# Optimization experiments

Hardware: AMD Instinct MI355X
Metric: run time of the kernel (lower is better)

Reference implementation:

```python
"""Two consecutive layers of a causal hybrid decoder trunk.

Each layer applies, in order:
  1. macaron half-step SwiGLU FFN (sandwich RMSNorm, residual weight 1/2)
  2. parallel token mixing on one normalised input: one combined input
     projection whose columns are partitioned among
       A) gated DeltaNet (short causal conv on q/k/v, chunked delta rule),
       B) native sparse attention (compressed / top-k selected / sliding window),
       C) gated linear attention (low-rank forget gate, chunked),
     and per-channel sigmoid merge gates; each branch is projected to D_MODEL,
     the branches are merged by their gates, then one output projection
     (sandwich RMSNorm around the whole sub-layer)
  3. macaron half-step SwiGLU FFN (sandwich RMSNorm, residual weight 1/2)
A single T5 relative-position bias table (32 buckets x NSA heads) is shared by
both layers and added to the logits of all three softmax branches of NSA.

Inputs: x (BATCH, SEQ, D_MODEL) float32; per-layer parameters stacked on a
leading DEPTH axis; rel_bias (32, NSA_HEADS).
Output: (BATCH, SEQ, D_MODEL).
"""
import math
import numpy as np
import jax
import jax.numpy as jnp
from jax import lax

D_MODEL = 1024
BATCH = 2
SEQ = 8192
DEPTH = 2

NORM_EPS = 1e-6
D_FF = 2816
FFN_RES_SCALE = 0.5

REL_BUCKETS = 32
REL_MAX_DIST = 128

GDN_HEADS = 4
GDN_DK = 128
GDN_DV = 128
GDN_CONV = 4
GDN_CHUNK = 64

NSA_HEADS = 8
NSA_GROUPS = 2
NSA_DK = 96
NSA_DV = 64
CMP_LEN = 32
CMP_STRIDE = 16
CMP_HIDDEN = 256
SEL_LEN = 64
SEL_TOPK = 16
WINDOW = 512
Q_BLOCK = 128

GLA_HEADS = 4
GLA_DK = 64
GLA_DV = 128
GLA_RANK = 16
GLA_TAU = 16
GLA_CHUNK = 16

N_BRANCH = 3
MASK_VALUE = -1e30

IN_COLUMNS = (
    ('gdn_q', GDN_HEADS * GDN_DK),
    ('gdn_k', GDN_HEADS * GDN_DK),
    ('gdn_v', GDN_HEADS * GDN_DV),
    ('gdn_z', GDN_HEADS * GDN_DV),
    ('gdn_b', GDN_HEADS),
    ('gdn_a', GDN_HEADS),
    ('nsa_q', NSA_HEADS * NSA_DK),
    ('nsa_kv_cmp', NSA_GROUPS * (NSA_DK + NSA_DV)),
    ('nsa_kv_sel', NSA_GROUPS * (NSA_DK + NSA_DV)),
    ('nsa_kv_win', NSA_GROUPS * (NSA_DK + NSA_DV)),
    ('nsa_gate', 3 * NSA_HEADS),
    ('gla_q', GLA_HEADS * GLA_DK),
    ('gla_k', GLA_HEADS * GLA_DK),
    ('gla_v', GLA_HEADS * GLA_DV),
    ('gla_r', GLA_HEADS * GLA_DV),
    ('gla_a', GLA_RANK),
    ('merge_gate', N_BRANCH * D_MODEL),
)
D_IN = sum(width for _, width in IN_COLUMNS)


def rms_norm(x, w, eps=NORM_EPS):
    xf = x.astype(jnp.float32)
    y = xf * lax.rsqrt(jnp.mean(xf * xf, axis=-1, keepdims=True) + eps)
    return (y * w.astype(jnp.float32)).astype(x.dtype)


def l2_normalize(t, eps=1e-6):
    t = t.astype(jnp.float32)
    return t * lax.rsqrt(jnp.sum(t * t, axis=-1, keepdims=True) + eps)


def swiglu(h, w_gate_up, w_down):
    g, u = jnp.split(h @ w_gate_up, 2, axis=-1)
    return (jax.nn.silu(g) * u) @ w_down


def macaron_ffn(x, norm_pre, w_gate_up, w_down, norm_post):
    y = swiglu(rms_norm(x, norm_pre), w_gate_up, w_down)
    return x + FFN_RES_SCALE * rms_norm(y, norm_post)


def split_columns(p):
    out = {}
    off = 0
    for name, width in IN_COLUMNS:
        out[name] = p[..., off:off + width]
        off += width
    return out


def rel_bucket(dist):
    """Causal T5 bucket of (query pos - key pos); negative distances clamp to 0."""
    n = jnp.maximum(dist, 0)
    max_exact = REL_BUCKETS // 2
    nf = jnp.maximum(n, 1).astype(jnp.float32)
    large = max_exact + (jnp.log(nf / max_exact) / math.log(REL_MAX_DIST / max_exact)
                         * (REL_BUCKETS - max_exact)).astype(jnp.int32)
    large = jnp.minimum(large, REL_BUCKETS - 1)
    return jnp.where(n < max_exact, n, large)


def causal_depthwise_conv(x, w):
    k_width, ch = w.shape
    return lax.conv_general_dilated(
        x, w[:, None, :].astype(x.dtype), window_strides=(1,),
        padding=[(k_width - 1, 0)], dimension_numbers=('NWC', 'WIO', 'NWC'),
        feature_group_count=ch)


def gated_deltanet(q, k, v, z, b, a, conv_w, a_log, dt_bias, norm_w):
    """Gated delta rule S_t = a_t (I - beta_t k_t k_t^T) S_{t-1} + beta_t k_t v_t^T, o_t = S_t^T q_t."""
    B, S, _ = q.shape
    H, dk, dv, C = GDN_HEADS, GDN_DK, GDN_DV, GDN_CHUNK
    N = S // C
    f32 = jnp.float32
    qkv = jax.nn.silu(causal_depthwise_conv(jnp.concatenate([q, k, v], axis=-1), conv_w))
    q, k, v = jnp.split(qkv, [H * dk, 2 * H * dk], axis=-1)
    q = l2_normalize(q.reshape(B, S, H, dk)) * dk ** -0.5
    k = l2_normalize(k.reshape(B, S, H, dk))
    v = v.reshape(B, S, H, dv)
    beta = jax.nn.sigmoid(b.astype(f32))
    g = -jnp.exp(a_log.astype(f32)) * jax.nn.softplus(a.astype(f32) + dt_bias.astype(f32))

    def chunk(t):
        return t.reshape(B, N, C, H, -1).transpose(0, 3, 1, 2, 4).astype(f32)

    qc, kc, vc = chunk(q), chunk(k), chunk(v)
    gc = jnp.cumsum(chunk(g[..., None])[..., 0], axis=-1)
    bc = chunk(beta[..., None])[..., 0]
    lower = jnp.tril(jnp.ones((C, C), bool))
    decay = jnp.exp(jnp.where(lower, gc[..., :, None] - gc[..., None, :], -jnp.inf))
    eye = jnp.eye(C, dtype=f32)
    kb = kc * bc[..., None]
    lmat = jnp.einsum('bhnid,bhnjd->bhnij', kb, kc) * decay * (1.0 - eye)
    rhs = jnp.concatenate([vc * bc[..., None], kb * jnp.exp(gc)[..., None]], axis=-1)
    sol = lax.linalg.triangular_solve(lmat + eye, rhs, left_side=True, lower=True)
    u, w = sol[..., :dv], sol[..., dv:]
    attn = jnp.einsum('bhnid,bhnjd->bhnij', qc, kc) * decay
    q_dec = qc * jnp.exp(gc)[..., None]
    k_dec = kc * jnp.exp(gc[..., -1:] - gc)[..., None]
    c_dec = jnp.exp(gc[..., -1])

    def step(state, xs):
        attn_n, u_n, w_n, q_n, k_n, d_n = xs
        v_new = u_n - jnp.einsum('bhcd,bhde->bhce', w_n, state)
        o = jnp.einsum('bhcd,bhde->bhce', q_n, state) + jnp.einsum('bhij,bhje->bhie', attn_n, v_new)
        state = state * d_n[..., None, None] + jnp.einsum('bhcd,bhce->bhde', k_n, v_new)
        return state, o

    xs = tuple(jnp.moveaxis(t, 2, 0) for t in (attn, u, w, q_dec, k_dec, c_dec))
    _, o = lax.scan(step, jnp.zeros((B, H, dk, dv), f32), xs)
    o = jnp.moveaxis(o, 0, 2).transpose(0, 2, 3, 1, 4).reshape(B, S, H, dv)
    o = rms_norm(o, norm_w) * jax.nn.silu(z.reshape(B, S, H, dv).astype(f32))
    return o.reshape(B, S, H * dv)


def compress_blocks(t, pe, w1, w2):
    """(B, S, G, d) -> (B, N_CMP, G, d): MLP over overlapping blocks (length CMP_LEN, stride CMP_STRIDE) with intra-block position embedding."""
    B, S, G, d = t.shape
    n_seg = S // CMP_STRIDE
    r = CMP_LEN // CMP_STRIDE
    n_cmp = n_seg - r + 1
    seg = t.reshape(B, n_seg, CMP_STRIDE, G, d)
    blocks = jnp.concatenate([seg[:, j:j + n_cmp] for j in range(r)], axis=2)
    blocks = blocks + pe[None, None, :, None, :]
    flat = blocks.transpose(0, 1, 3, 2, 4).reshape(B, n_cmp, G, CMP_LEN * d)
    return jax.nn.gelu(flat @ w1) @ w2


def native_sparse_attention(q, kv_cmp, kv_sel, kv_win, gate_logits, rel_bias,
                            pe_k, w1_k, w2_k, pe_v, w1_v, w2_v):
    B, S, _ = q.shape
    G, HPG = NSA_GROUPS, NSA_HEADS // NSA_GROUPS
    dk, dv = NSA_DK, NSA_DV
    f32 = jnp.float32
    n_q = S // Q_BLOCK
    n_cmp = (S - CMP_LEN) // CMP_STRIDE + 1
    n_sel = S // SEL_LEN
    k_top = min(SEL_TOPK, n_sel)
    scale = dk ** -0.5

    def split_kv(kv):
        kv = kv.reshape(B, S, G, dk + dv)
        return kv[..., :dk], kv[..., dk:]

    k_c, v_c = split_kv(kv_cmp)
    k_s, v_s = split_kv(kv_sel)
    k_w, v_w = split_kv(kv_win)
    k_cmp = compress_blocks(k_c, pe_k, w1_k, w2_k)
    v_cmp = compress_blocks(v_c, pe_v, w1_v, w2_v)
    k_blk = k_s.reshape(B, n_sel, SEL_LEN, G, dk).transpose(0, 3, 1, 2, 4)
    v_blk = v_s.reshape(B, n_sel, SEL_LEN, G, dv).transpose(0, 3, 1, 2, 4)
    pad = ((0, 0), (WINDOW, 0), (0, 0), (0, 0))
    k_wp, v_wp = jnp.pad(k_w, pad), jnp.pad(v_w, pad)

    cmp_end = jnp.arange(n_cmp) * CMP_STRIDE + CMP_LEN - 1
    c_start = np.arange(n_cmp) * CMP_STRIDE
    s_start = np.arange(n_sel) * SEL_LEN
    overlap = jnp.asarray(((c_start[:, None] < s_start[None, :] + SEL_LEN)
                           & (c_start[:, None] + CMP_LEN > s_start[None, :])).astype(np.float32))
    tbl = rel_bias.astype(f32)
    tbl_g = tbl.reshape(REL_BUCKETS, G, HPG).transpose(1, 0, 2)
    bi = jnp.arange(B)[:, None, None, None]
    gi = jnp.arange(G)[None, None, :, None]
    sel_ids = jnp.arange(n_sel)
    kw_off = jnp.arange(WINDOW + Q_BLOCK) - WINDOW

    def head_bias(dist):
        bias = tbl[rel_bucket(dist)]
        return bias.reshape(dist.shape[0], dist.shape[1], G, HPG).transpose(2, 3, 0, 1)

    def block(args):
        i, qb, gb = args
        q0 = i * Q_BLOCK
        t = q0 + jnp.arange(Q_BLOCK)
        dist_c = t[:, None] - cmp_end[None, :]
        valid_c = dist_c >= 0
        s_c = jnp.einsum('bghqd,bngd->bghqn', qb, k_cmp).astype(f32) * scale + head_bias(dist_c)
        p_c = jax.nn.softmax(jnp.where(valid_c, s_c, MASK_VALUE), axis=-1)
        p_c = p_c * jnp.any(valid_c, axis=-1)[:, None]
        o_c = jnp.einsum('bghqn,bngd->bqghd', p_c.astype(v_cmp.dtype), v_cmp)
        imp = jnp.einsum('bghqn,ns->bqgs', p_c, overlap)
        blk_t = (t // SEL_LEN)[:, None]
        forced = (sel_ids == 0) | (sel_ids == blk_t) | (sel_ids == blk_t - 1)
        future = sel_ids > blk_t
        imp = jnp.where(forced[:, None, :], jnp.inf, jnp.where(future[:, None, :], -jnp.inf, imp))
        _, sel = lax.top_k(imp, k_top)
        k_g = k_blk[bi, gi, sel].reshape(B, Q_BLOCK, G, k_top * SEL_LEN, dk)
        v_g = v_blk[bi, gi, sel].reshape(B, Q_BLOCK, G, k_top * SEL_LEN, dv)
        pos = (sel[..., None] * SEL_LEN + jnp.arange(SEL_LEN)).reshape(B, Q_BLOCK, G, k_top * SEL_LEN)
        dist_s = t[None, :, None, None] - pos
        bias_s = tbl_g[gi, rel_bucket(dist_s)].transpose(0, 2, 4, 1, 3)
        s_s = jnp.einsum('bghqd,bqgsd->bghqs', qb, k_g).astype(f32) * scale + bias_s
        valid_s = (dist_s >= 0).transpose(0, 2, 1, 3)[:, :, None]
        p_s = jax.nn.softmax(jnp.where(valid_s, s_s, MASK_VALUE), axis=-1)
        o_s = jnp.einsum('bghqs,bqgsd->bqghd', p_s.astype(v_g.dtype), v_g)
        k_wb = lax.dynamic_slice_in_dim(k_wp, q0, WINDOW + Q_BLOCK, axis=1)
        v_wb = lax.dynamic_slice_in_dim(v_wp, q0, WINDOW + Q_BLOCK, axis=1)
        kpos = q0 + kw_off
        dist_w = t[:, None] - kpos[None, :]
        valid_w = (dist_w >= 0) & (dist_w < WINDOW) & (kpos[None, :] >= 0)
        s_w = jnp.einsum('bghqd,bkgd->bghqk', qb, k_wb).astype(f32) * scale + head_bias(dist_w)
        p_w = jax.nn.softmax(jnp.where(valid_w, s_w, MASK_VALUE), axis=-1)
        o_w = jnp.einsum('bghqk,bkgd->bqghd', p_w.astype(v_wb.dtype), v_wb)
        gb = gb.reshape(B, Q_BLOCK, G, HPG, 3)
        o = gb[..., 0:1] * o_c + gb[..., 1:2] * o_s + gb[..., 2:3] * o_w
        return o.reshape(B, Q_BLOCK, NSA_HEADS * dv)

    qb = q.reshape(B, n_q, Q_BLOCK, G, HPG, dk).transpose(1, 0, 3, 4, 2, 5)
    gates = jax.nn.sigmoid(gate_logits.astype(f32)).reshape(B, S, NSA_HEADS, 3)
    gb = gates.reshape(B, n_q, Q_BLOCK, NSA_HEADS, 3).transpose(1, 0, 2, 3, 4)
    out = lax.map(block, (jnp.arange(n_q), qb, gb))
    return out.transpose(1, 0, 2, 3).reshape(B, S, NSA_HEADS * dv)


def gated_linear_attention(q, k, v, r, a_low, gate_w, gate_b, norm_w):
    """GLA: S_t = diag(alpha_t) S_{t-1} + k_t^T v_t, o_t = q_t S_t, alpha = sigmoid(x W1 W2 + b)^(1/tau)."""
    B, S, _ = q.shape
    H, dk, dv, C = GLA_HEADS, GLA_DK, GLA_DV, GLA_CHUNK
    N = S // C
    f32 = jnp.float32
    log_a = jax.nn.log_sigmoid((a_low @ gate_w + gate_b).astype(f32)) / GLA_TAU

    def chunk(t, d):
        return t.reshape(B, N, C, H, d).transpose(0, 3, 1, 2, 4).astype(f32)

    qc = chunk(q, dk) * dk ** -0.5
    kc = chunk(k, dk)
    vc = chunk(v, dv)
    bc = jnp.cumsum(chunk(log_a, dk), axis=-2)
    lower = jnp.tril(jnp.ones((C, C), bool))[..., None]
    dec = jnp.exp(jnp.where(lower, bc[..., :, None, :] - bc[..., None, :, :], -jnp.inf))
    attn = jnp.einsum('bhnid,bhnjd,bhnijd->bhnij', qc, kc, dec)
    o_intra = jnp.einsum('bhnij,bhnje->bhnie', attn, vc)
    q_dec = qc * jnp.exp(bc)
    k_dec = kc * jnp.exp(bc[..., -1:, :] - bc)
    c_dec = jnp.exp(bc[..., -1, :])

    def step(state, xs):
        q_n, k_n, v_n, d_n = xs
        o = jnp.einsum('bhcd,bhde->bhce', q_n, state)
        state = state * d_n[..., None] + jnp.einsum('bhcd,bhce->bhde', k_n, v_n)
        return state, o

    xs = tuple(jnp.moveaxis(t, 2, 0) for t in (q_dec, k_dec, vc, c_dec))
    _, o_inter = lax.scan(step, jnp.zeros((B, H, dk, dv), f32), xs)
    o = jnp.moveaxis(o_inter, 0, 2) + o_intra
    o = o.transpose(0, 2, 3, 1, 4).reshape(B, S, H, dv)
    o = rms_norm(o, norm_w) * jax.nn.silu(r.reshape(B, S, H, dv).astype(f32))
    return o.reshape(B, S, H * dv)


def token_mixing(h, rel_bias, w_in, gdn_conv_w, gdn_a_log, gdn_dt_bias, gdn_norm_w,
                 nsa_pe_k, nsa_cmp_k_w1, nsa_cmp_k_w2, nsa_pe_v, nsa_cmp_v_w1, nsa_cmp_v_w2,
                 gla_gate_w, gla_gate_b, gla_norm_w,
                 w_branch_gdn, w_branch_nsa, w_branch_gla, w_out):
    B, S, D = h.shape
    p = split_columns(h @ w_in)
    o_a = gated_deltanet(p['gdn_q'], p['gdn_k'], p['gdn_v'], p['gdn_z'], p['gdn_b'], p['gdn_a'],
                         gdn_conv_w, gdn_a_log, gdn_dt_bias, gdn_norm_w).astype(h.dtype)
    o_b = native_sparse_attention(p['nsa_q'], p['nsa_kv_cmp'], p['nsa_kv_sel'], p['nsa_kv_win'],
                                  p['nsa_gate'], rel_bias, nsa_pe_k, nsa_cmp_k_w1, nsa_cmp_k_w2,
                                  nsa_pe_v, nsa_cmp_v_w1, nsa_cmp_v_w2).astype(h.dtype)
    o_c = gated_linear_attention(p['gla_q'], p['gla_k'], p['gla_v'], p['gla_r'], p['gla_a'],
                                 gla_gate_w, gla_gate_b, gla_norm_w).astype(h.dtype)
    gates = jax.nn.sigmoid(p['merge_gate'].astype(jnp.float32)).astype(h.dtype).reshape(B, S, N_BRANCH, D)
    merged = (gates[:, :, 0] * (o_a @ w_branch_gdn)
              + gates[:, :, 1] * (o_b @ w_branch_nsa)
              + gates[:, :, 2] * (o_c @ w_branch_gla))
    return merged @ w_out


def setup_inputs(seed: int = 0) -> dict:
    key = jax.random.key(seed)
    keys = iter(jax.random.split(key, 40))
    f32 = jnp.float32
    L = DEPTH

    def dense(shape, fan_in):
        return jax.random.normal(next(keys), shape, f32) * fan_in ** -0.5

    def gain(shape):
        return 1.0 + 0.05 * jax.random.normal(next(keys), shape, f32)

    x = jax.random.normal(next(keys), (BATCH, SEQ, D_MODEL), f32)
    rel_bias = 0.2 * jax.random.normal(next(keys), (REL_BUCKETS, NSA_HEADS), f32)
    gdn_a_log = jnp.log(jax.random.uniform(next(keys), (L, GDN_HEADS), f32, minval=1.0, maxval=16.0))
    dt = jnp.exp(jax.random.uniform(next(keys), (L, GDN_HEADS), f32,
                                    minval=math.log(1e-3), maxval=math.log(1e-1)))
    gdn_dt_bias = dt + jnp.log(-jnp.expm1(-dt))
    return {
        "x": x,
        "rel_bias": rel_bias,
        "ffn1_norm_pre": gain((L, D_MODEL)),
        "ffn1_w_gate_up": dense((L, D_MODEL, 2 * D_FF), D_MODEL),
        "ffn1_w_down": dense((L, D_FF, D_MODEL), D_FF),
        "ffn1_norm_post": gain((L, D_MODEL)),
        "mix_norm_pre": gain((L, D_MODEL)),
        "w_in": dense((L, D_MODEL, D_IN), D_MODEL),
        "gdn_conv_w": dense((L, GDN_CONV, GDN_HEADS * (2 * GDN_DK + GDN_DV)), GDN_CONV),
        "gdn_a_log": gdn_a_log,
        "gdn_dt_bias": gdn_dt_bias,
        "gdn_norm_w": gain((L, GDN_DV)),
        "nsa_pe_k": dense((L, CMP_LEN, NSA_DK), NSA_DK),
        "nsa_cmp_k_w1": dense((L, CMP_LEN * NSA_DK, CMP_HIDDEN), CMP_LEN * NSA_DK),
        "nsa_cmp_k_w2": dense((L, CMP_HIDDEN, NSA_DK), CMP_HIDDEN),
        "nsa_pe_v": dense((L, CMP_LEN, NSA_DV), NSA_DV),
        "nsa_cmp_v_w1": dense((L, CMP_LEN * NSA_DV, CMP_HIDDEN), CMP_LEN * NSA_DV),
        "nsa_cmp_v_w2": dense((L, CMP_HIDDEN, NSA_DV), CMP_HIDDEN),
        "gla_gate_w": dense((L, GLA_RANK, GLA_HEADS * GLA_DK), GLA_RANK),
        "gla_gate_b": 0.1 * jax.random.normal(next(keys), (L, GLA_HEADS * GLA_DK), f32),
        "gla_norm_w": gain((L, GLA_DV)),
        "w_branch_gdn": dense((L, GDN_HEADS * GDN_DV, D_MODEL), GDN_HEADS * GDN_DV),
        "w_branch_nsa": dense((L, NSA_HEADS * NSA_DV, D_MODEL), NSA_HEADS * NSA_DV),
        "w_branch_gla": dense((L, GLA_HEADS * GLA_DV, D_MODEL), GLA_HEADS * GLA_DV),
        "w_out": dense((L, D_MODEL, D_MODEL), D_MODEL),
        "mix_norm_post": gain((L, D_MODEL)),
        "ffn2_norm_pre": gain((L, D_MODEL)),
        "ffn2_w_gate_up": dense((L, D_MODEL, 2 * D_FF), D_MODEL),
        "ffn2_w_down": dense((L, D_FF, D_MODEL), D_FF),
        "ffn2_norm_post": gain((L, D_MODEL)),
    }


def reference(x, rel_bias,
              ffn1_norm_pre, ffn1_w_gate_up, ffn1_w_down, ffn1_norm_post,
              mix_norm_pre, w_in, gdn_conv_w, gdn_a_log, gdn_dt_bias, gdn_norm_w,
              nsa_pe_k, nsa_cmp_k_w1, nsa_cmp_k_w2, nsa_pe_v, nsa_cmp_v_w1, nsa_cmp_v_w2,
              gla_gate_w, gla_gate_b, gla_norm_w,
              w_branch_gdn, w_branch_nsa, w_branch_gla, w_out, mix_norm_post,
              ffn2_norm_pre, ffn2_w_gate_up, ffn2_w_down, ffn2_norm_post):
    for l in range(DEPTH):
        x = macaron_ffn(x, ffn1_norm_pre[l], ffn1_w_gate_up[l], ffn1_w_down[l], ffn1_norm_post[l])
        y = token_mixing(rms_norm(x, mix_norm_pre[l]), rel_bias, w_in[l],
                         gdn_conv_w[l], gdn_a_log[l], gdn_dt_bias[l], gdn_norm_w[l],
                         nsa_pe_k[l], nsa_cmp_k_w1[l], nsa_cmp_k_w2[l],
                         nsa_pe_v[l], nsa_cmp_v_w1[l], nsa_cmp_v_w2[l],
                         gla_gate_w[l], gla_gate_b[l], gla_norm_w[l],
                         w_branch_gdn[l], w_branch_nsa[l], w_branch_gla[l], w_out[l])
        x = x + rms_norm(y, mix_norm_post[l])
        x = macaron_ffn(x, ffn2_norm_pre[l], ffn2_w_gate_up[l], ffn2_w_down[l], ffn2_norm_post[l])
    return x
```

## Files before the change

### kernel.hip

```cpp
#include <hip/hip_runtime.h>
#include <cstdio>
#include <cstdint>
#ifndef MK_ONE_LAUNCH
#define MK_ONE_LAUNCH 1
#endif
namespace pg8 {
#define PG8_LAS __attribute__((address_space(3)))
typedef unsigned short bf16_t;
typedef short bf16x8 __attribute__((ext_vector_type(8)));
typedef float f32x4 __attribute__((ext_vector_type(4)));
typedef unsigned u32x4 __attribute__((ext_vector_type(4)));
typedef unsigned u32x2 __attribute__((ext_vector_type(2)));
constexpr int BM = 256, BK = 64, HALF = 128, HTB = HALF * BK * 2  , STAGE_BYTES = 8 * HTB, NXCD = 8, WGM = 8;

__host__ __device__ __forceinline__ int lds_byte(int r, int c) { const int st = (r >> 4) * 2 + (c >> 5), rr = r & 15, cc = c & 31, ob = rr * 64 + cc * 2; return st * 1024 + (ob ^ (((ob >> 9) & 1) << 5)); }
__host__ __device__ __forceinline__ void stage_rc(int b, int& R, int& C) { const int st = b / 1024, sb = b % 1024, swz = sb ^ (((sb >> 9) & 1) << 5); R = (st >> 1) * 16 + swz / 64; C = (st & 1) * 32 + (swz % 64) / 2; }
__host__ __device__ __forceinline__ int perm32(int rho) { const int n = rho >> 4, i = rho & 15; return 8 * (i >> 2) + 4 * n + (i & 3); }

struct Unit { int pm, pn; };
struct Gemm { const bf16_t* A; const bf16_t* Bt; int M, N, K, lda, ldb; };

struct StaticOrder {
    int nM, nN, nwg, G, c;
    __host__ __device__ void init(int M, int N, int G_, int c_) { nM = M / BM; nN = N / BM; nwg = nM * nN; G = G_; c = c_; }
    __host__ __device__ bool next(int i, Unit& u) const {
        const long L = (long)i * G + c; if (L >= nwg) return false;
        int wgid = (int)L; { const int q = nwg / NXCD, r = nwg % NXCD, xcd = wgid % NXCD, off = wgid / NXCD; wgid = (xcd < r ? xcd * (q + 1) : r * (q + 1) + (xcd - r) * q) + off; }
        const int nig = WGM * nN, gid = wgid / nig, fm = gid * WGM, gsz = (nM - fm) < WGM ? (nM - fm) : WGM;
        u.pm = fm + ((wgid % nig) % gsz); u.pn = (wgid % nig) / gsz; return true;
    }
    __device__ __forceinline__ void a_ready(const Unit&) const {}
    __device__ __forceinline__ void done(const Unit&) const {}
};

struct OneTile { int pm, pn; __device__ __forceinline__ bool next(int i, Unit& u) const { if (i) return false; u.pm = pm; u.pn = pn; return true; }
    __device__ __forceinline__ void a_ready(const Unit&) const {} __device__ __forceinline__ void done(const Unit&) const {} };
__device__ __forceinline__ unsigned cvt_pk_bf16(float lo, float hi) { unsigned r; asm volatile("v_cvt_pk_bf16_f32 %0, %1, %2" : "=v"(r) : "v"(lo), "v"(hi)); return r; }
__device__ __forceinline__ float bflo(unsigned w) { return __uint_as_float(w << 16); }
__device__ __forceinline__ float bfhi(unsigned w) { return __uint_as_float(w & 0xffff0000u); }
__device__ __forceinline__ float sigmoid_f(float x) { return __builtin_amdgcn_rcpf(1.f + __expf(-x)); }

struct EpiSwiglu {
    static constexpr bool PERM = true, AFTER_DRAIN = false;
    bf16_t* H; int ldh;
    __device__ __forceinline__ void operator()(const f32x4 (&acc)[2][2][4][2], const Unit& u, int wr, int wc, int fr, int fq) const {
        const int row0 = u.pm * BM + wr * 64 + fr, j0 = u.pn * HALF + wc * 32 + 8 * fq;
#pragma unroll
        for (int ai = 0; ai < 2; ++ai)
#pragma unroll
            for (int m = 0; m < 4; ++m) {
                bf16_t* p = H + (size_t)(row0 + ai * HALF + m * 16) * ldh + j0;
                float h[8];
#pragma unroll
                for (int n = 0; n < 2; ++n)
#pragma unroll
                    for (int i = 0; i < 4; ++i) { const float g = acc[ai][0][m][n][i], uu = acc[ai][1][m][n][i]; h[n * 4 + i] = g * sigmoid_f(g) * uu; }
                u32x4 w; w.x = cvt_pk_bf16(h[0], h[1]); w.y = cvt_pk_bf16(h[2], h[3]); w.z = cvt_pk_bf16(h[4], h[5]); w.w = cvt_pk_bf16(h[6], h[7]);
                *(u32x4*)p = w;
                asm volatile("" ::: "memory");
            }
    }
};
struct EpiGelu {
    static constexpr bool PERM = false, AFTER_DRAIN = false;
    bf16_t* Hd; const float* bias;
    __device__ __forceinline__ void operator()(const f32x4 (&acc)[2][2][4][2], const Unit& u, int wr, int wc, int fr, int fq) const {
        const int row0 = u.pm * BM + wr * 64 + fr, col0 = wc * 32 + 4 * fq;
#pragma unroll
        for (int bj = 0; bj < 2; ++bj)
#pragma unroll
            for (int n = 0; n < 2; ++n) { const int c = col0 + bj * HALF + n * 16; const f32x4 bv = *(const f32x4*)(bias + c);
#pragma unroll
                for (int ai = 0; ai < 2; ++ai)
#pragma unroll
                    for (int m = 0; m < 4; ++m) { f32x4 v = acc[ai][bj][m][n] + bv;
#pragma unroll
                        for (int i = 0; i < 4; ++i) { const float x = v[i]; const float u2 = 1.5957691216057308f * (x + 0.044715f * x * x * x); v[i] = x * (1.f - __builtin_amdgcn_rcpf(1.f + __expf(u2))); }
                        u32x2 w; w.x = cvt_pk_bf16(v[0], v[1]); w.y = cvt_pk_bf16(v[2], v[3]);
                        *(u32x2*)(Hd + (size_t)(row0 + ai * HALF + m * 16) * 256 + c) = w; asm volatile("" ::: "memory"); } }
    }
};
struct EpiF32 {
    static constexpr bool PERM = false, AFTER_DRAIN = false;
    float* Y; int ldc;
    __device__ __forceinline__ void operator()(const f32x4 (&acc)[2][2][4][2], const Unit& u, int wr, int wc, int fr, int fq) const {
        const int row0 = u.pm * BM + wr * 64 + fr, col0 = u.pn * BM + wc * 32 + 4 * fq;
#pragma unroll
        for (int ai = 0; ai < 2; ++ai)
#pragma unroll
            for (int m = 0; m < 4; ++m) { float* p = Y + (size_t)(row0 + ai * HALF + m * 16) * ldc + col0;
#pragma unroll
                for (int bj = 0; bj < 2; ++bj)
#pragma unroll
                    for (int n = 0; n < 2; ++n) *(f32x4*)(p + bj * HALF + n * 16) = acc[ai][bj][m][n]; }
    }
};
struct EpiWin {
    static constexpr bool PERM = true, AFTER_DRAIN = false;
    bf16_t* PA; float* SM; bf16_t* G; bf16_t* KCF; bf16_t* VCF;
    __device__ __forceinline__ void operator()(const f32x4 (&acc)[2][2][4][2], const Unit& u, int wr, int wc, int fr, int fq) const {
        const int row0 = u.pm * BM + wr * 64 + fr, cw = wc * 32 + 8 * fq;
        const bool gate = u.pn >= 21;
#pragma unroll
        for (int ai = 0; ai < 2; ++ai)
#pragma unroll
            for (int m = 0; m < 4; ++m) { const size_t row = (size_t)(row0 + ai * HALF + m * 16);
#pragma unroll
                for (int bj = 0; bj < 2; ++bj) {
                    f32x4 v0 = acc[ai][bj][m][0], v1 = acc[ai][bj][m][1];
                    if (gate) {
#pragma unroll
                        for (int i = 0; i < 4; ++i) { v0[i] = sigmoid_f(v0[i]); v1[i] = sigmoid_f(v1[i]); }
                    }
                    u32x4 w; w.x = cvt_pk_bf16(v0[0], v0[1]); w.y = cvt_pk_bf16(v0[2], v0[3]); w.z = cvt_pk_bf16(v1[0], v1[1]); w.w = cvt_pk_bf16(v1[2], v1[3]);
                    if (gate) *(u32x4*)(G + row * 3072 + (u.pn - 21) * BM + bj * HALF + cw) = w;
                    else {
                        const int col = u.pn * BM + bj * HALF + cw;
                        *(u32x4*)(PA + row * 5376 + col) = w;
                        if (col >= 5312) { float* s = SM + row * 64 + (col - 5312); *(f32x4*)s = v0; *(f32x4*)(s + 4) = v1; }
                        if (col >= 2816 && col < 3136) { const int off = col - 2816, gg = off >= 160, c = off - gg * 160;
                            if (c < 96) *(u32x4*)(KCF + ((size_t)gg * 8192 + row) * 96 + c) = w; else *(u32x4*)(VCF + ((size_t)gg * 8192 + row) * 64 + (c - 96)) = w; }
                    }
                    asm volatile("" ::: "memory");
                }
            }
    }
};
struct EpiMerge {
    static constexpr bool PERM = false, AFTER_DRAIN = false;
    const bf16_t* G; float* RMW; bf16_t* MG; int STEP;
    __device__ __forceinline__ void operator()(const f32x4 (&acc)[2][2][4][2], const Unit& u, int wr, int wc, int fr, int fq) const {
        const int row0 = u.pm * BM + wr * 64 + fr, col0 = u.pn * BM + wc * 32 + 4 * fq;
#pragma unroll
        for (int ai = 0; ai < 2; ++ai)
#pragma unroll
            for (int m = 0; m < 4; ++m) { const size_t row = (size_t)(row0 + ai * HALF + m * 16);
#pragma unroll
                for (int bj = 0; bj < 2; ++bj)
#pragma unroll
                    for (int n = 0; n < 2; ++n) { const int c = col0 + bj * HALF + n * 16;
                        const u32x2 gw = *(const u32x2*)(G + row * 3072 + c);
                        f32x4 v = acc[ai][bj][m][n]; v[0] *= bflo(gw.x); v[1] *= bfhi(gw.x); v[2] *= bflo(gw.y); v[3] *= bfhi(gw.y);
                        float* r = RMW + row * 1024 + c;
                        if (STEP == 0) *(f32x4*)r = v;
                        else if (STEP == 1) *(f32x4*)r = *(const f32x4*)r + v;
                        else { v = *(const f32x4*)r + v; u32x2 w; w.x = cvt_pk_bf16(v[0], v[1]); w.y = cvt_pk_bf16(v[2], v[3]); *(u32x2*)(MG + row * 1024 + c) = w; }
                    }
            }
    }
};

template <class Epi, class Sched, bool ALIGN_EPI = false, bool SP2 = false>
__device__ __forceinline__ void gemm_phase(PG8_LAS unsigned char* lds, const Gemm g, const Sched& S, const Epi& E) {
    int tid_ = threadIdx.x; asm volatile("" : "+v"(tid_));
    const int tid = tid_, wid = __builtin_amdgcn_readfirstlane(tid >> 6), lane = tid & 63, wr = wid >> 2, wc = wid & 3, fr = lane & 15, fq = lane >> 4;
    const int K = g.K, nt = K / BK, lda = g.lda, ldb = g.ldb;
    unsigned voffA[2], voffB[2];
#pragma unroll
    for (int i = 0; i < 2; ++i) { int R, C; stage_rc(tid * 16 + i * 8192, R, C); const int Rb = Epi::PERM ? ((R & ~31) + perm32(R & 31)) : R;
        voffA[i] = (unsigned)(R * lda + C) * 2u; voffB[i] = (unsigned)(Rb * ldb + C) * 2u; }
    const size_t kstep = (size_t)(BK * 2);
    const size_t hstepA = (size_t)HALF * lda * 2, tstepA = 2 * hstepA;
    const size_t hstep = (size_t)HALF * ldb * 2;
    const size_t tstep = 2 * hstep;
    const unsigned ldsw = (unsigned)wid * 1024u;
    const int aoff = lds_byte(wr * 64 + fr, fq * 8), boff = lds_byte(wc * 32 + fr, fq * 8);
#define PG8_SA(b, h) (((b) * 2 + (h)) * HTB)
#define PG8_SB(b, h) ((4 + (b) * 2 + (h)) * HTB)
#define PG8_STAGE(bufoff, gbase, voff) do { _Pragma("unroll") for (int _i = 0; _i < 2; ++_i) \
        __builtin_amdgcn_global_load_lds((const unsigned*)((const char*)(gbase) + (voff)[_i]), (PG8_LAS unsigned*)(lds + (bufoff) + ldsw + _i * 8192), 16, 0, 0); } while (0)
#define PG8_LDA(dst, b, h) do { _Pragma("unroll") for (int m = 0; m < 4; ++m) _Pragma("unroll") for (int k = 0; k < 2; ++k) dst[m][k] = *(const PG8_LAS bf16x8*)(lds + PG8_SA(b, h) + aoff + m * 2048 + k * 1024); } while (0)
#define PG8_LDB(dst, b, h) do { _Pragma("unroll") for (int n = 0; n < 2; ++n) _Pragma("unroll") for (int k = 0; k < 2; ++k) dst[n][k] = *(const PG8_LAS bf16x8*)(lds + PG8_SB(b, h) + boff + n * 2048 + k * 1024); } while (0)
#define PG8_MMA(ai, bj, At, Bt) do { __builtin_amdgcn_s_setprio(1); _Pragma("unroll") for (int m = 0; m < 4; ++m) _Pragma("unroll") for (int n = 0; n < 2; ++n) _Pragma("unroll") for (int k = 0; k < 2; ++k) \
        acc[ai][bj][m][n] = __builtin_amdgcn_mfma_f32_16x16x32_bf16(Bt[n][k], At[m][k], acc[ai][bj][m][n], 0, 0, 0); __builtin_amdgcn_s_setprio(0); } while (0)
#define PG8_WAIT_V(n) asm volatile("s_waitcnt vmcnt(" #n ")" ::: "memory")
#define PG8_WAIT_L(n) asm volatile("s_waitcnt lgkmcnt(" #n ")" ::: "memory")
#define PG8_BAR __builtin_amdgcn_s_barrier()
#define PG8_SCHED __builtin_amdgcn_sched_barrier(0)
    Unit cur, nxt; int ui = 0;
    if (!S.next(0, cur)) return;
    f32x4 acc[2][2][4][2];
#pragma unroll
    for (int a = 0; a < 2; ++a)
#pragma unroll
        for (int b = 0; b < 2; ++b)
#pragma unroll
            for (int m = 0; m < 4; ++m)
#pragma unroll
                for (int n = 0; n < 2; ++n) acc[a][b][m][n] = (f32x4){0.f, 0.f, 0.f, 0.f};
    bf16x8 At[4][2], B0[2][2], B1[2][2];
    const char* cA = (const char*)g.A + (size_t)cur.pm * tstepA; const char* cB = (const char*)g.Bt + (size_t)cur.pn * tstep;
    S.a_ready(cur);
    if constexpr (SP2) {
        PG8_STAGE(PG8_SB(0, 0), cB, voffB); PG8_STAGE(PG8_SB(0, 1), cB + hstep, voffB); PG8_STAGE(PG8_SA(0, 0), cA, voffA); PG8_STAGE(PG8_SA(0, 1), cA + hstepA, voffA);
        if (wr == 1) PG8_BAR;
        PG8_WAIT_V(2); PG8_BAR;
        PG8_STAGE(PG8_SB(1, 0), cB + kstep, voffB); PG8_STAGE(PG8_SA(1, 0), cA + kstep, voffA); PG8_STAGE(PG8_SB(1, 1), cB + hstep + kstep, voffB);
        PG8_WAIT_V(6); PG8_BAR;
    } else {
        PG8_STAGE(PG8_SB(0, 0), cB, voffB); PG8_STAGE(PG8_SA(0, 0), cA, voffA); PG8_STAGE(PG8_SB(0, 1), cB + hstep, voffB); PG8_STAGE(PG8_SA(0, 1), cA + hstepA, voffA);
        if (wr == 1) PG8_BAR;
        PG8_WAIT_V(4); PG8_BAR;
        PG8_STAGE(PG8_SB(1, 0), cB + kstep, voffB); PG8_STAGE(PG8_SA(1, 0), cA + kstep, voffA); PG8_STAGE(PG8_SB(1, 1), cB + hstep + kstep, voffB);
        PG8_WAIT_V(6); PG8_BAR;
    }
    for (;;) {
        const bool has_next = S.next(ui + 1, nxt);
        const char* nA = has_next ? (const char*)g.A + (size_t)nxt.pm * tstepA : cA; const char* nB = has_next ? (const char*)g.Bt + (size_t)nxt.pn * tstep : cB;
        for (int t = 0; t < nt; t += 2) {
            const bool last = (t == nt - 2);
            const char* a1 = cA + (size_t)(t + 1) * kstep;
            const char* a2 = last ? nA : cA + (size_t)(t + 2) * kstep; const char* b2 = last ? nB : cB + (size_t)(t + 2) * kstep;
            const char* a3 = a2 + kstep; const char* b3 = b2 + kstep;
            if (last && has_next) S.a_ready(nxt);
            if constexpr (SP2) {
            PG8_LDB(B0, 0, 0); PG8_LDB(B1, 0, 1); PG8_SCHED; PG8_LDA(At, 0, 0); PG8_STAGE(PG8_SA(1, 1), a1 + hstepA, voffA);
            PG8_WAIT_V(8); PG8_WAIT_L(0); PG8_BAR; PG8_MMA(0, 0, At, B0); PG8_MMA(0, 1, At, B1); PG8_BAR; PG8_SCHED;
            PG8_LDA(At, 0, 1); PG8_STAGE(PG8_SB(0, 0), b2, voffB); PG8_STAGE(PG8_SB(0, 1), b2 + hstep, voffB); PG8_STAGE(PG8_SA(0, 0), a2, voffA);
            PG8_WAIT_V(8); PG8_WAIT_L(0); PG8_BAR; PG8_MMA(1, 0, At, B0); PG8_MMA(1, 1, At, B1); PG8_BAR; PG8_SCHED;
            PG8_LDB(B0, 1, 0); PG8_LDB(B1, 1, 1); PG8_SCHED; PG8_LDA(At, 1, 0); PG8_STAGE(PG8_SA(0, 1), a2 + hstepA, voffA);
            PG8_WAIT_V(8); PG8_WAIT_L(0); PG8_BAR; PG8_MMA(0, 0, At, B0); PG8_MMA(0, 1, At, B1); PG8_BAR; PG8_SCHED;
            PG8_LDA(At, 1, 1); PG8_STAGE(PG8_SB(1, 0), b3, voffB); PG8_STAGE(PG8_SB(1, 1), b3 + hstep, voffB); PG8_STAGE(PG8_SA(1, 0), a3, voffA);
            PG8_WAIT_V(8); PG8_WAIT_L(0); PG8_BAR; PG8_MMA(1, 0, At, B0); PG8_MMA(1, 1, At, B1); PG8_BAR; PG8_SCHED;
            } else {
            PG8_LDB(B0, 0, 0); PG8_SCHED; PG8_LDA(At, 0, 0); PG8_STAGE(PG8_SA(1, 1), a1 + hstepA, voffA);
            PG8_WAIT_L(8); PG8_BAR; PG8_WAIT_L(0); PG8_MMA(0, 0, At, B0); PG8_BAR; PG8_SCHED;
            PG8_LDB(B1, 0, 1); PG8_STAGE(PG8_SB(0, 0), b2, voffB);
            PG8_BAR; PG8_WAIT_L(0); PG8_MMA(0, 1, At, B1); PG8_BAR;
            PG8_LDA(At, 0, 1); PG8_STAGE(PG8_SA(0, 0), a2, voffA);
            PG8_BAR; PG8_WAIT_L(0); PG8_MMA(1, 0, At, B0); PG8_BAR; PG8_SCHED;
            PG8_STAGE(PG8_SB(0, 1), b2 + hstep, voffB);
            PG8_WAIT_V(6); PG8_BAR; PG8_MMA(1, 1, At, B1); PG8_BAR;
            PG8_LDB(B0, 1, 0); PG8_SCHED; PG8_LDA(At, 1, 0); PG8_STAGE(PG8_SA(0, 1), a2 + hstepA, voffA);
            PG8_WAIT_L(8); PG8_BAR; PG8_WAIT_L(0); PG8_MMA(0, 0, At, B0); PG8_BAR; PG8_SCHED;
            PG8_LDB(B1, 1, 1); PG8_STAGE(PG8_SB(1, 0), b3, voffB);
            PG8_BAR; PG8_WAIT_L(0); PG8_MMA(0, 1, At, B1); PG8_BAR;
            PG8_LDA(At, 1, 1); PG8_STAGE(PG8_SA(1, 0), a3, voffA);
            PG8_BAR; PG8_WAIT_L(0); PG8_MMA(1, 0, At, B0); PG8_BAR; PG8_SCHED;
            PG8_STAGE(PG8_SB(1, 1), b3 + hstep, voffB);
            PG8_WAIT_V(6); PG8_BAR; PG8_MMA(1, 1, At, B1); PG8_BAR;
            }
        }
        if constexpr (ALIGN_EPI) { if (wr == 0) PG8_BAR; }
        if constexpr (!Epi::AFTER_DRAIN) { E(acc, cur, wr, wc, fr, fq); S.done(cur); }
        if (!has_next) break;
#pragma unroll
        for (int a = 0; a < 2; ++a)
#pragma unroll
            for (int b = 0; b < 2; ++b)
#pragma unroll
                for (int m = 0; m < 4; ++m)
#pragma unroll
                    for (int n = 0; n < 2; ++n) acc[a][b][m][n] = (f32x4){0.f, 0.f, 0.f, 0.f};
        cur = nxt; cA = nA; cB = nB; ++ui;
        if constexpr (ALIGN_EPI) { if (wr == 1) PG8_BAR; }
    }
    PG8_WAIT_V(0);
    if constexpr (!ALIGN_EPI) { if (wr == 0) PG8_BAR; }
    PG8_BAR;
    if constexpr (Epi::AFTER_DRAIN) { E.fused(acc, cur, wr, wc, fr, fq, lds, wid, lane); S.done(cur); }
#undef PG8_SA
#undef PG8_SB
#undef PG8_STAGE
#undef PG8_LDA
#undef PG8_LDB
#undef PG8_MMA
#undef PG8_WAIT_V
#undef PG8_WAIT_L
#undef PG8_BAR
#undef PG8_SCHED
}
}

constexpr int NWAVES = 8, NTHR = 512;
constexpr int NBATCH = 2, SEQ = 8192, MTOK = NBATCH * SEQ, DM = 1024, DFF = 2816, DIN_SRC = 8432, NIN = 8448, NPA = 5376, NMG = 3072, DEPTH = 2;
constexpr float NORM_EPS = 1e-6f;
constexpr int PA_GQ = 0, PA_GK = 512, PA_GV = 1024, PA_GZ = 1536, PA_NQ = 2048, PA_KC = 2816, PA_KS = 3136, PA_KW = 3456, PA_LQ = 3776, PA_LK = 4032, PA_LV = 4288, PA_LR = 4800, PA_SM = 5312;
constexpr size_t MiB = 1u << 20;
constexpr size_t WS_CTL = 0, CTL_ZERO_BYTES = 1 * MiB;
constexpr size_t WS_WGU = 1 * MiB, WS_WD = 12 * MiB, WS_WIN = WS_WD + 5632 * 1024, WS_WB = WS_WIN + (size_t)NIN * DM * 2, WS_WO = WS_WB + 3 * MiB;
constexpr size_t WS_XN = 40 * MiB, WS_A = 72 * MiB, WS_G = 160 * MiB, WS_O = 208 * MiB, WS_QKV = 232 * MiB, WS_SM = 290 * MiB, WS_GATES = 258 * MiB, WS_ORAW = 259 * MiB, WS_VTS = 270 * MiB, WS_VTW = 272 * MiB, WS_KCMP = 275 * MiB, WS_KCL = WS_KCMP + 256 * 1024, WS_VCT = WS_KCMP + 512 * 1024, WS_END = 276 * MiB;
constexpr size_t WS_H = WS_A, WS_Y = WS_G;
constexpr size_t WS_RMW = WS_A, WS_MG = WS_A + 32 * MiB, WS_YB = WS_A + 48 * MiB;
static_assert(WS_WO + 2 * MiB <= WS_XN && WS_Y + 64 * MiB <= WS_QKV && WS_YB + 32 * MiB <= WS_G, "ws map");
constexpr int CW_BAR = 4096, CW_Q = 8192;
constexpr int RING_BYTES = 131072, LDSCTL_OFF = RING_BYTES, MISC_OFF = LDSCTL_OFF + 320, BTAB_OFF = RING_BYTES + 1024, RELB_OFF = RING_BYTES + 1536, LDS_BYTES = 147456;

#define GAS __attribute__((address_space(1)))
#define LAS __attribute__((address_space(3)))
typedef unsigned short bf16;
typedef unsigned v4u __attribute__((ext_vector_type(4)));
typedef unsigned v2u __attribute__((ext_vector_type(2)));
typedef float f32x4 __attribute__((ext_vector_type(4)));
#define LDS_WAIT() asm volatile("s_waitcnt lgkmcnt(0)" ::: "memory")
typedef float f32x2_t __attribute__((ext_vector_type(2))); typedef __bf16 bf16x2_t __attribute__((ext_vector_type(2)));
__device__ __forceinline__ unsigned pk2(float lo, float hi) { f32x2_t v = {lo, hi}; bf16x2_t r = __builtin_convertvector(v, bf16x2_t); return __builtin_bit_cast(unsigned, r); }
__device__ __forceinline__ unsigned f2bf(float f) { return pk2(f, 0.f) & 0xffffu; }
__device__ __forceinline__ float bf2f(bf16 h) { return __uint_as_float((unsigned)h << 16); }
__device__ __forceinline__ float bflo(unsigned w) { return __uint_as_float(w << 16); }
__device__ __forceinline__ float bfhi(unsigned w) { return __uint_as_float(w & 0xffff0000u); }
__device__ __forceinline__ float wave_sum(float v) {
#pragma unroll
    for (int o = 1; o < 64; o <<= 1) v += __shfl_xor(v, o);
    return v;
}
__device__ __forceinline__ float wave_max(float v) {
#pragma unroll
    for (int o = 1; o < 64; o <<= 1) v = fmaxf(v, __shfl_xor(v, o));
    return v;
}
__device__ __forceinline__ float sigmoidf_(float x) { return 1.f / (1.f + expf(-x)); }
__device__ __forceinline__ float siluf_(float x) { return x / (1.f + expf(-x)); }
__device__ __forceinline__ float softplusf_(float x) { return x > 20.f ? x : log1pf(expf(x)); }
__device__ __forceinline__ float logsigmoidf_(float x) { return fminf(x, 0.f) - log1pf(expf(-fabsf(x))); }
__device__ __forceinline__ float gelu_tanhf_(float x) { return 0.5f * x * (1.f + tanhf(0.7978845608028654f * (x + 0.044715f * x * x * x))); }

#define XB_TMO      128
#define XB_XCNT(j)  (256  + 64 * (j))
#define XB_XSUB(j)  (1280 + 64 * (j))
#define XB_XGEN(j)  (2304 + 64 * (j))
#define XB_TOP      3328
#define XB_TOPGEN   3392
#define XCD_BAR_WORDS 3456
#define XB_SPIN_CAP (1u << 22)
__device__ __forceinline__ unsigned xb_ld(unsigned* p)              { return __hip_atomic_load(p, __ATOMIC_RELAXED, __HIP_MEMORY_SCOPE_AGENT); }
__device__ __forceinline__ unsigned xb_add(unsigned* p, unsigned v) { return __hip_atomic_fetch_add(p, v, __ATOMIC_RELAXED, __HIP_MEMORY_SCOPE_AGENT); }
__device__ __forceinline__ unsigned xb_xcc_id() { return (unsigned)__builtin_amdgcn_s_getreg((3 << 11) | 20) & 0xFu; }
#define XB_SPIN(cond, bar) do { unsigned _sp = 0; while (cond) { __builtin_amdgcn_s_sleep(1); \
    if ((++_sp & 255u) == 0u) { if (xb_ld(&(bar)[XB_TMO])) break; if (_sp > XB_SPIN_CAP) { atomicAdd(&(bar)[XB_TMO], 1u); break; } } } } while (0)
struct XcdBarrier { unsigned* bar; unsigned x; volatile LAS unsigned* st; };
__device__ __forceinline__ XcdBarrier xcd_barrier_post(unsigned* bar, volatile LAS unsigned* st) {
    XcdBarrier b; b.bar = bar; b.x = xb_xcc_id(); b.st = st;
    if (threadIdx.x == 0) (void)xb_add(&bar[XB_XCNT(b.x)], 1u);
    return b;
}
__device__ __forceinline__ void xcd_barrier_complete(unsigned* bar, unsigned x, unsigned& nloc, unsigned& nx) {
    const unsigned G = gridDim.x * gridDim.y * gridDim.z;
    unsigned sum, cnt, mine, sp = 0u;
    for (;;) {
        sum = 0u; cnt = 0u; mine = 0u;
#pragma unroll
        for (unsigned j = 0; j < 16; ++j) { const unsigned c = xb_ld(&bar[XB_XCNT(j)]); sum += c; cnt += (c > 0u) ? 1u : 0u; mine = (j == x) ? c : mine; }
        if (sum == G) break;
        __builtin_amdgcn_s_sleep(1);
        if ((++sp & 255u) == 0u) { if (xb_ld(&bar[XB_TMO])) break; if (sp > XB_SPIN_CAP) { atomicAdd(&bar[XB_TMO], 1u); break; } }
    }
    nloc = mine > 0u ? mine : 1u; nx = cnt > 0u ? cnt : 1u;
}
__device__ __forceinline__ void xcd_barrier(const XcdBarrier& b) {
    asm volatile("s_waitcnt vmcnt(0)" ::: "memory");
    __syncthreads();
    if (threadIdx.x == 0) {
        unsigned* bar = b.bar;
        __builtin_amdgcn_s_waitcnt(0);
        unsigned nloc = b.st[0], nx = b.st[1];
        if (nloc == 0u) { xcd_barrier_complete(bar, b.x, nloc, nx); b.st[0] = nloc; b.st[1] = nx; }
        const unsigned old = xb_add(&bar[XB_XSUB(b.x)], 1u);
        const unsigned gen = old / nloc;
        if (old + 1u == (gen + 1u) * nloc) {
            __builtin_amdgcn_fence(__ATOMIC_RELEASE, "agent");
            asm volatile("s_waitcnt vmcnt(0)" ::: "memory");
            const unsigned og = xb_add(&bar[XB_TOP], 1u);
            const unsigned tg = og / nx;
            if (og + 1u == (tg + 1u) * nx) xb_add(&bar[XB_TOPGEN], 1u);
            else XB_SPIN(xb_ld(&bar[XB_TOPGEN]) == tg, bar);
            __builtin_amdgcn_fence(__ATOMIC_ACQUIRE, "agent");
            xb_add(&bar[XB_XGEN(b.x)], 1u);
            asm volatile("s_waitcnt vmcnt(0)" ::: "memory");
        } else {
            XB_SPIN(xb_ld(&bar[XB_XGEN(b.x)]) == gen, bar);
            __builtin_amdgcn_fence(__ATOMIC_ACQUIRE, "agent");
            asm volatile("s_waitcnt vmcnt(0)" ::: "memory");
        }
    }
    __syncthreads();
}

constexpr int MAXPH = 128;
struct Args { const float* in[30]; float* out; unsigned char* ws; int ph_lo, ph_hi; unsigned short prog[MAXPH]; };
enum { I_X = 0, I_RELB, I_F1PRE, I_F1GU, I_F1D, I_F1POST, I_MPRE, I_WIN, I_CONVW, I_ALOG, I_DTB, I_GDNNW, I_PEK, I_W1K, I_W2K, I_PEV, I_W1V, I_W2V, I_GGW, I_GGB, I_GLANW, I_WBG, I_WBN, I_WBL, I_WOUT, I_MPOST, I_F2PRE, I_F2GU, I_F2D, I_F2POST };

template <class RowMap>
__device__ __forceinline__ void transpose_item(const float* W, int K, int N, bf16* WT, LAS float* scr, int item, int lane, const RowMap& rm) {
    const int nblk = (N + 31) / 32, kb = item / nblk, nb = item % nblk, k0 = 64 * kb, n0 = 32 * nb;
    const bool okc = (n0 + (lane & 31)) < N;
#pragma unroll 8
    for (int i = 0; i < 32; ++i) { const int kk = 2 * i + (lane >> 5); scr[kk * 33 + (lane & 31)] = okc ? W[(size_t)(k0 + kk) * N + n0 + (lane & 31)] : 0.f; }
    LDS_WAIT(); asm volatile("" ::: "memory");
    const int c = lane & 7;
#pragma unroll
    for (int j = 0; j < 4; ++j) { const int n = (lane >> 3) + 8 * j; const LAS float* s = scr + (8 * c) * 33 + n;
        v4u o; o.x = pk2(s[0 * 33], s[1 * 33]); o.y = pk2(s[2 * 33], s[3 * 33]); o.z = pk2(s[4 * 33], s[5 * 33]); o.w = pk2(s[6 * 33], s[7 * 33]);
        if (n0 + n < N) *(v4u*)(WT + (size_t)rm(n0 + n) * K + k0 + 8 * c) = o; }
    LDS_WAIT(); asm volatile("" ::: "memory");
}
struct MapId { __device__ __forceinline__ int operator()(int n) const { return n; } };
struct MapGU { __device__ __forceinline__ int operator()(int n) const { const int u = n >= DFF, j = u ? n - DFF : n; return 256 * (j >> 7) + 128 * u + (j & 127); } };
struct MapWin { __device__ __forceinline__ int operator()(int c) const {
    if (c < 2048) return c;
    if (c < 2056) return PA_SM + (c - 2048);
    if (c < 2824) return PA_NQ + (c - 2056);
    if (c < 3784) return PA_KC + (c - 2824);
    if (c < 3808) return PA_SM + 8 + (c - 3784);
    if (c < 5344) return PA_LQ + (c - 3808);
    if (c < 5360) return PA_SM + 32 + (c - 5344);
    return NPA + (c - 5360); } };

__device__ __forceinline__ void row_pass(const float* xin, const float* y, const float* wpost, float scale, float* xout, const float* wnext, bf16* xn, int lane) {
    f32x4 v[4];
#pragma unroll
    for (int j = 0; j < 4; ++j) v[j] = ((const f32x4*)xin)[lane + 64 * j];
    if (y) {
        f32x4 yv[4]; float s = 0.f;
#pragma unroll
        for (int j = 0; j < 4; ++j) { yv[j] = ((const f32x4*)y)[lane + 64 * j]; s += (yv[j].x * yv[j].x + yv[j].y * yv[j].y) + (yv[j].z * yv[j].z + yv[j].w * yv[j].w); }
        const float r = scale / sqrtf(wave_sum(s) * (1.f / DM) + NORM_EPS);
#pragma unroll
        for (int j = 0; j < 4; ++j) { const f32x4 w = ((const f32x4*)wpost)[lane + 64 * j]; v[j] = v[j] + yv[j] * w * r; }
    }
    if (xout) {
#pragma unroll
        for (int j = 0; j < 4; ++j) ((f32x4*)xout)[lane + 64 * j] = v[j];
    }
    if (xn) {
        float s = 0.f;
#pragma unroll
        for (int j = 0; j < 4; ++j) s += (v[j].x * v[j].x + v[j].y * v[j].y) + (v[j].z * v[j].z + v[j].w * v[j].w);
        const float r = 1.f / sqrtf(wave_sum(s) * (1.f / DM) + NORM_EPS);
#pragma unroll
        for (int j = 0; j < 4; ++j) { const f32x4 w = ((const f32x4*)wnext)[lane + 64 * j]; const f32x4 o = v[j] * w * r;
            v2u pk; pk.x = pk2(o.x, o.y); pk.y = pk2(o.z, o.w); ((v2u*)xn)[lane + 64 * j] = pk; }
    }
}

__device__ __forceinline__ void gdn_out_item(const float* ORAW, const bf16* PA, const float* nw, bf16* OA, int t, int h, int lane) {
    const float o0 = ORAW[(size_t)t * 512 + h * 128 + 2 * lane], o1 = ORAW[(size_t)t * 512 + h * 128 + 2 * lane + 1];
    const float rr = 1.f / sqrtf(wave_sum(o0 * o0 + o1 * o1) * (1.f / 128.f) + NORM_EPS);
    const unsigned z = *(const unsigned*)(PA + (size_t)t * NPA + PA_GZ + h * 128 + 2 * lane);
    *(unsigned*)(OA + (size_t)t * 512 + h * 128 + 2 * lane) = pk2(o0 * rr * nw[2 * lane] * siluf_(bflo(z)), o1 * rr * nw[2 * lane + 1] * siluf_(bfhi(z)));
}

typedef short bf16x8 __attribute__((ext_vector_type(8)));
#define MFMA16(a, b, c) __builtin_amdgcn_mfma_f32_16x16x32_bf16((a), (b), (c), 0, 0, 0)
__device__ __forceinline__ int kperm32(int p) { const int q = p >> 3, j = p & 7; return j < 4 ? 4 * q + j : 16 + 4 * q + (j - 4); }
__device__ __forceinline__ bf16x8 pack_ctiles(const f32x4& t0, const f32x4& t1) {
    v4u w; w.x = pk2(t0[0], t0[1]); w.y = pk2(t0[2], t0[3]); w.z = pk2(t1[0], t1[1]); w.w = pk2(t1[2], t1[3]); return __builtin_bit_cast(bf16x8, w);
}
constexpr int GLA_CH = 64, NCHUNK = SEQ / 64;
constexpr size_t GLA_QD = 0, GLA_KT = GLA_QD + (size_t)NCHUNK * 4 * 8192, GLA_AI = GLA_KT + (size_t)NCHUNK * 4 * 8192, GLA_CD = GLA_AI + (size_t)NCHUNK * 4 * 8192, GLA_BYTES = GLA_CD + (size_t)NCHUNK * 4 * 256, GLA_VBYTES = (size_t)NCHUNK * 4 * 16384;
__device__ __forceinline__ void gla_prep_item(const bf16* PA, const float* SM, const float* ggw, const float* ggb, unsigned char* img, unsigned char* imgv, int n, int h, float* sl, int tid) {
    float* Qs = sl; float* Ks = sl + 64 * 65; float* BC = sl + 2 * 64 * 65; bf16* Vs = (bf16*)(sl + 3 * 64 * 65);
    const int t0 = n * 64, ch = n * 4 + h, lane = tid & 63, wave = tid >> 6;
    __syncthreads();
    {
        const int c = tid >> 3, dg = tid & 7;
        const bf16* row = PA + (size_t)(t0 + c) * NPA;
        const v4u q8 = *(const v4u*)(row + PA_LQ + h * 64 + dg * 8), k8 = *(const v4u*)(row + PA_LK + h * 64 + dg * 8);
        const float qv[8] = {bflo(q8.x), bfhi(q8.x), bflo(q8.y), bfhi(q8.y), bflo(q8.z), bfhi(q8.z), bflo(q8.w), bfhi(q8.w)};
        const float kv[8] = {bflo(k8.x), bfhi(k8.x), bflo(k8.y), bfhi(k8.y), bflo(k8.z), bfhi(k8.z), bflo(k8.w), bfhi(k8.w)};
        const float* al = SM + (size_t)(t0 + c) * 64 + 32;
        float x[8];
#pragma unroll
        for (int j = 0; j < 8; ++j) x[j] = ggb[h * 64 + dg * 8 + j];
#pragma unroll
        for (int r = 0; r < 16; ++r) { const float a = al[r];
#pragma unroll
            for (int j = 0; j < 8; ++j) x[j] += a * ggw[r * 256 + h * 64 + dg * 8 + j]; }
#pragma unroll
        for (int j = 0; j < 8; ++j) { const int d = dg * 8 + j; Qs[c * 65 + d] = qv[j] * 0.125f; Ks[c * 65 + d] = kv[j]; BC[c * 65 + d] = logsigmoidf_(x[j]) * (1.f / 16.f); }
        const v4u va = *(const v4u*)(row + PA_LV + h * 128 + dg * 16), vb = *(const v4u*)(row + PA_LV + h * 128 + dg * 16 + 8);
        *(v4u*)(Vs + c * 136 + dg * 16) = va; *(v4u*)(Vs + c * 136 + dg * 16 + 8) = vb;
    }
    __syncthreads();
    if (tid < 64) { float run = 0.f; for (int c = 0; c < 64; ++c) { run += BC[c * 65 + tid]; BC[c * 65 + tid] = run; } }
    __syncthreads();
    {
        bf16* QD = (bf16*)(img + GLA_QD) + (size_t)ch * 4096; bf16* KT = (bf16*)(img + GLA_KT) + (size_t)ch * 4096; float* CD = (float*)(img + GLA_CD) + (size_t)ch * 64;
        const int r = tid >> 3, pg = tid & 7;
        float o[8];
#pragma unroll
        for (int j = 0; j < 8; ++j) { const int p = pg * 8 + j, d = (p & 32) + kperm32(p & 31); o[j] = Qs[r * 65 + d] * expf(BC[r * 65 + d]); }
        v4u w; w.x = pk2(o[0], o[1]); w.y = pk2(o[2], o[3]); w.z = pk2(o[4], o[5]); w.w = pk2(o[6], o[7]);
        *(v4u*)(QD + r * 64 + pg * 8) = w;
#pragma unroll
        for (int j = 0; j < 8; ++j) { const int c = pg * 8 + j; o[j] = Ks[c * 65 + r] * expf(BC[63 * 65 + r] - BC[c * 65 + r]); }
        w.x = pk2(o[0], o[1]); w.y = pk2(o[2], o[3]); w.z = pk2(o[4], o[5]); w.w = pk2(o[6], o[7]);
        *(v4u*)(KT + r * 64 + pg * 8) = w;
        if (tid < 64) CD[tid] = expf(BC[63 * 65 + tid]);
        bf16* VI = (bf16*)(imgv) + (size_t)ch * 8192;
#pragma unroll
        for (int i = 0; i < 2; ++i) { const int f = tid + 512 * i, ws = f >> 7, kk = (f >> 6) & 1, l = f & 63, q = l >> 4, col = l & 15;
            unsigned short e[8];
#pragma unroll
            for (int j = 0; j < 8; ++j) e[j] = Vs[(32 * kk + 8 * q + j) * 136 + 16 * ws + col];
            v4u vw; vw.x = e[0] | ((unsigned)e[1] << 16); vw.y = e[2] | ((unsigned)e[3] << 16); vw.z = e[4] | ((unsigned)e[5] << 16); vw.w = e[6] | ((unsigned)e[7] << 16);
            *(v4u*)(VI + (size_t)f * 8) = vw; }
    }
    {
        bf16* AI = (bf16*)(img + GLA_AI) + (size_t)ch * 4096;
        const int q = lane >> 4, fr = lane & 15;
#pragma unroll 1
        for (int i = 0; i < 2; ++i) { const int tl = wave + 8 * i, ib = tl >> 2, jb = tl & 3;
            f32x4 acc = {0.f, 0.f, 0.f, 0.f};
            if (jb <= ib) {
#pragma unroll
                for (int kk = 0; kk < 2; ++kk) { float a[8], b[8];
#pragma unroll
                    for (int j = 0; j < 8; ++j) { const int d = 32 * kk + 8 * q + j; const float ref = ib > 0 ? BC[(16 * ib - 1) * 65 + d] : 0.f;
                        a[j] = Qs[(16 * ib + fr) * 65 + d] * expf(BC[(16 * ib + fr) * 65 + d] - ref);
                        b[j] = Ks[(16 * jb + fr) * 65 + d] * expf(ref - BC[(16 * jb + fr) * 65 + d]); }
                    v4u aw, bw; aw.x = pk2(a[0], a[1]); aw.y = pk2(a[2], a[3]); aw.z = pk2(a[4], a[5]); aw.w = pk2(a[6], a[7]);
                    bw.x = pk2(b[0], b[1]); bw.y = pk2(b[2], b[3]); bw.z = pk2(b[4], b[5]); bw.w = pk2(b[6], b[7]);
                    acc = MFMA16(__builtin_bit_cast(bf16x8, aw), __builtin_bit_cast(bf16x8, bw), acc); }
            }
#pragma unroll
            for (int r = 0; r < 4; ++r) { const int row = 4 * q + r; float v = acc[r]; if (jb == ib && fr > row) v = 0.f; AI[(16 * ib + row) * 64 + 16 * jb + fr] = (bf16)f2bf(v); }
        }
    }
}
constexpr int GLA_BUF = 3 * 64 * 144 + 256;
__device__ __forceinline__ void gla_scan_block(const unsigned char* img, const unsigned char* imgv, bf16* OC, int h, unsigned char* lds, int tid) {
    const int lane = tid & 63, ws = __builtin_amdgcn_readfirstlane(tid >> 6), q = lane >> 4, fr = lane & 15;
    f32x4 S[4];
#pragma unroll
    for (int i = 0; i < 4; ++i) S[i] = (f32x4){0.f, 0.f, 0.f, 0.f};
    v4u st[3]; v4u stc = {0u, 0u, 0u, 0u}; v4u vB[2];
#define GLA_FETCH(N) do { const int ch_ = (N) * 4 + h; \
        st[0] = *(const v4u*)(img + GLA_QD + (size_t)ch_ * 8192 + tid * 16); st[1] = *(const v4u*)(img + GLA_AI + (size_t)ch_ * 8192 + tid * 16); st[2] = *(const v4u*)(img + GLA_KT + (size_t)ch_ * 8192 + tid * 16); \
        if (tid < 16) stc = *(const v4u*)(img + GLA_CD + (size_t)ch_ * 256 + tid * 16); \
        vB[0] = *(const v4u*)(imgv + (size_t)ch_ * 16384 + (ws * 2 + 0) * 1024 + lane * 16); vB[1] = *(const v4u*)(imgv + (size_t)ch_ * 16384 + (ws * 2 + 1) * 1024 + lane * 16); } while (0)
#define GLA_PUT(B) do { unsigned char* b_ = lds + (B) * GLA_BUF; const int r_ = tid >> 3, c_ = tid & 7; \
        *(v4u*)(b_ + r_ * 144 + c_ * 16) = st[0]; *(v4u*)(b_ + 64 * 144 + r_ * 144 + c_ * 16) = st[1]; *(v4u*)(b_ + 2 * 64 * 144 + r_ * 144 + c_ * 16) = st[2]; \
        if (tid < 16) *(v4u*)(b_ + 3 * 64 * 144 + tid * 16) = stc; } while (0)
    __syncthreads();
    GLA_FETCH(0); GLA_PUT(0);
    __syncthreads();
    for (int n = 0; n < NCHUNK; ++n) {
        const unsigned char* b = lds + (n & 1) * GLA_BUF;
        const v4u vb0 = vB[0], vb1 = vB[1];
        if (n + 1 < NCHUNK) GLA_FETCH(n + 1);
        const bf16x8 v0 = __builtin_bit_cast(bf16x8, vb0), v1 = __builtin_bit_cast(bf16x8, vb1);
        const bf16x8 s0 = pack_ctiles(S[0], S[1]), s1 = pack_ctiles(S[2], S[3]);
        f32x4 o[4];
        bf16x8 qa[4][2], aa[6];
#pragma unroll
        for (int m = 0; m < 4; ++m) { const unsigned char* ar = b + (16 * m + fr) * 144 + q * 16;
            qa[m][0] = *(const bf16x8*)(ar); qa[m][1] = *(const bf16x8*)(ar + 64); aa[m] = *(const bf16x8*)(ar + 64 * 144); if (m >= 2) aa[2 + m] = *(const bf16x8*)(ar + 64 * 144 + 64); }
        __builtin_amdgcn_sched_barrier(0);
#pragma unroll
        for (int m = 0; m < 4; ++m) {
            f32x4 acc = {0.f, 0.f, 0.f, 0.f};
            acc = MFMA16(qa[m][0], s0, acc); acc = MFMA16(qa[m][1], s1, acc); acc = MFMA16(aa[m], v0, acc);
            if (m >= 2) acc = MFMA16(aa[2 + m], v1, acc);
            o[m] = acc;
        }
        bf16x8 kf[4][2]; f32x4 cdv[4];
#pragma unroll
        for (int dt = 0; dt < 4; ++dt) { const unsigned char* kr = b + 2 * 64 * 144 + (16 * dt + fr) * 144 + q * 16; kf[dt][0] = *(const bf16x8*)(kr); kf[dt][1] = *(const bf16x8*)(kr + 64);
            cdv[dt] = *(const f32x4*)(b + 3 * 64 * 144 + (16 * dt + 4 * q) * 4); }
        __builtin_amdgcn_sched_barrier(0);
#pragma unroll
        for (int dt = 0; dt < 4; ++dt) { f32x4 acc = S[dt] * cdv[dt]; acc = MFMA16(kf[dt][0], v0, acc); acc = MFMA16(kf[dt][1], v1, acc); S[dt] = acc; }
#pragma unroll
        for (int m = 0; m < 4; ++m)
#pragma unroll
            for (int r = 0; r < 4; ++r) OC[(size_t)(64 * n + 16 * m + 4 * q + r) * 512 + h * 128 + 16 * ws + fr] = (bf16)f2bf(o[m][r]);
        if (n + 1 < NCHUNK) GLA_PUT((n + 1) & 1);
        asm volatile("s_waitcnt lgkmcnt(0)" ::: "memory"); __builtin_amdgcn_s_barrier(); asm volatile("" ::: "memory");
    }
#undef GLA_FETCH
#undef GLA_PUT
}
__device__ __forceinline__ void out_norm_item(bf16* O, const bf16* PA, int gcol, const float* nw, int t, int h, int lane) {
    const unsigned ow = *(const unsigned*)(O + (size_t)t * 512 + h * 128 + 2 * lane);
    const float o0 = bflo(ow), o1 = bfhi(ow);
    const float rr = 1.f / sqrtf(wave_sum(o0 * o0 + o1 * o1) * (1.f / 128.f) + NORM_EPS);
    const unsigned z = *(const unsigned*)(PA + (size_t)t * NPA + gcol + h * 128 + 2 * lane);
    *(unsigned*)(O + (size_t)t * 512 + h * 128 + 2 * lane) = pk2(o0 * rr * nw[2 * lane] * siluf_(bflo(z)), o1 * rr * nw[2 * lane + 1] * siluf_(bfhi(z)));
}

constexpr size_t GDN_WI = 0, GDN_QI = GDN_WI + (size_t)NCHUNK * 4 * 16384, GDN_AT = GDN_QI + (size_t)NCHUNK * 4 * 16384, GDN_KT = GDN_AT + (size_t)NCHUNK * 4 * 8192,
                 GDN_UI = GDN_KT + (size_t)NCHUNK * 4 * 16384, GDN_DV = GDN_UI + (size_t)NCHUNK * 4 * 16384, GDN_BYTES = GDN_DV + (size_t)NCHUNK * 4 * 768;
__device__ __forceinline__ int pperm32(int k) { const int half = (k >> 4) & 1, fr = k & 15; return 8 * (fr >> 2) + 4 * half + (fr & 3); }
__device__ __forceinline__ void gdn_prep_chunk(const bf16* PA, const float* SM, const float* convw, const float* alog, const float* dtb, unsigned char* img, int n, int h, unsigned char* lds, int tid) {
    bf16* Qn = (bf16*)lds; bf16* Kn = (bf16*)(lds + 17408); bf16* Rt = (bf16*)(lds + 34816); bf16* Ts = (bf16*)(lds + 71680); float* Ls = (float*)(lds + 80896); float* gv = (float*)(lds + 98304);
    const int t0 = n * 64, ch = n * 4 + h, lane = tid & 63, wave = tid >> 6, q = lane >> 4, fr = lane & 15;
    __syncthreads();
    {
        const int c = tid >> 3, g8 = tid & 7, t = t0 + c;
        float val[3][16];
#pragma unroll
        for (int w = 0; w < 3; ++w) {
            const int c0 = w * 512 + h * 128 + g8 * 16;
#pragma unroll
            for (int i = 0; i < 16; ++i) val[w][i] = 0.f;
#pragma unroll
            for (int j = 0; j < 4; ++j) { const int tt = t - 3 + j;
                if (tt >= 0) {
                    const v4u xa = *(const v4u*)(PA + (size_t)tt * NPA + c0), xb = *(const v4u*)(PA + (size_t)tt * NPA + c0 + 8);
                    const float x[16] = {bflo(xa.x), bfhi(xa.x), bflo(xa.y), bfhi(xa.y), bflo(xa.z), bfhi(xa.z), bflo(xa.w), bfhi(xa.w), bflo(xb.x), bfhi(xb.x), bflo(xb.y), bfhi(xb.y), bflo(xb.z), bfhi(xb.z), bflo(xb.w), bfhi(xb.w)};
                    const f32x4* wp = (const f32x4*)(convw + j * 1536 + c0);
#pragma unroll
                    for (int i4 = 0; i4 < 4; ++i4) { const f32x4 wv = wp[i4]; val[w][4 * i4] += wv.x * x[4 * i4]; val[w][4 * i4 + 1] += wv.y * x[4 * i4 + 1]; val[w][4 * i4 + 2] += wv.z * x[4 * i4 + 2]; val[w][4 * i4 + 3] += wv.w * x[4 * i4 + 3]; }
                } }
#pragma unroll
            for (int i = 0; i < 16; ++i) val[w][i] = siluf_(val[w][i]);
        }
        float sq = 0.f, sk = 0.f;
#pragma unroll
        for (int i = 0; i < 16; ++i) { sq += val[0][i] * val[0][i]; sk += val[1][i] * val[1][i]; }
        sq += __shfl_xor(sq, 1); sq += __shfl_xor(sq, 2); sq += __shfl_xor(sq, 4);
        sk += __shfl_xor(sk, 1); sk += __shfl_xor(sk, 2); sk += __shfl_xor(sk, 4);
        const float rq = 0.08838834764831845f / sqrtf(sq + 1e-6f), rk = 1.f / sqrtf(sk + 1e-6f);
        const float beta = sigmoidf_(SM[(size_t)t * 64 + h]);
        v4u w0, w1;
        w0.x = pk2(val[0][0] * rq, val[0][1] * rq); w0.y = pk2(val[0][2] * rq, val[0][3] * rq); w0.z = pk2(val[0][4] * rq, val[0][5] * rq); w0.w = pk2(val[0][6] * rq, val[0][7] * rq);
        w1.x = pk2(val[0][8] * rq, val[0][9] * rq); w1.y = pk2(val[0][10] * rq, val[0][11] * rq); w1.z = pk2(val[0][12] * rq, val[0][13] * rq); w1.w = pk2(val[0][14] * rq, val[0][15] * rq);
        *(v4u*)(Qn + c * 136 + g8 * 16) = w0; *(v4u*)(Qn + c * 136 + g8 * 16 + 8) = w1;
        w0.x = pk2(val[1][0] * rk, val[1][1] * rk); w0.y = pk2(val[1][2] * rk, val[1][3] * rk); w0.z = pk2(val[1][4] * rk, val[1][5] * rk); w0.w = pk2(val[1][6] * rk, val[1][7] * rk);
        w1.x = pk2(val[1][8] * rk, val[1][9] * rk); w1.y = pk2(val[1][10] * rk, val[1][11] * rk); w1.z = pk2(val[1][12] * rk, val[1][13] * rk); w1.w = pk2(val[1][14] * rk, val[1][15] * rk);
        *(v4u*)(Kn + c * 136 + g8 * 16) = w0; *(v4u*)(Kn + c * 136 + g8 * 16 + 8) = w1;
#pragma unroll
        for (int i = 0; i < 16; ++i) Rt[(g8 * 16 + i) * 72 + c] = (bf16)f2bf(beta * val[2][i]);
        if (g8 == 0) { gv[c] = -expf(alog[h]) * softplusf_(SM[(size_t)t * 64 + 4 + h] + dtb[h]); gv[64 + c] = beta; }
    }
    __syncthreads();
    if (wave == 0) {
        float x = gv[lane];
#pragma unroll
        for (int off = 1; off < 64; off <<= 1) { const float y = __shfl_up(x, off); if (lane >= off) x += y; }
        gv[128 + lane] = x; gv[192 + lane] = expf(x);
    }
    __syncthreads();
    {
        const int c = tid >> 3, g8 = tid & 7; const float s = gv[64 + c] * gv[192 + c];
#pragma unroll
        for (int i = 0; i < 16; ++i) Rt[(128 + g8 * 16 + i) * 72 + c] = (bf16)f2bf(s * bf2f(Kn[c * 136 + g8 * 16 + i]));
    }
    {
        bf16* AT = (bf16*)(img + GDN_AT) + (size_t)ch * 4096;
#pragma unroll 1
        for (int job = wave; job < 26; job += 8) {
            int ib, jb; const bool isq = job >= 10;
            if (!isq) { int r = job; ib = 0; while (r > ib) { r -= ib + 1; ++ib; } jb = r; } else { ib = (job - 10) >> 2; jb = (job - 10) & 3; }
            f32x4 acc = {0.f, 0.f, 0.f, 0.f};
            if (jb <= ib) {
                const bf16* ap = (isq ? Qn : Kn) + (16 * ib + fr) * 136 + q * 8; const bf16* bp = Kn + (16 * jb + fr) * 136 + q * 8;
#pragma unroll
                for (int kk = 0; kk < 4; ++kk) acc = MFMA16(*(const bf16x8*)(ap + 32 * kk), *(const bf16x8*)(bp + 32 * kk), acc);
            }
            const int j = 16 * jb + fr; const float gj = gv[128 + j];
#pragma unroll
            for (int r = 0; r < 4; ++r) { const int i = 16 * ib + 4 * q + r; const float dec = expf(fminf(gv[128 + i] - gj, 0.f));
                if (!isq) Ls[i * 68 + j] = (j < i) ? gv[64 + i] * acc[r] * dec : 0.f;
                else AT[i * 64 + 32 * (jb >> 1) + 8 * (fr >> 2) + 4 * (jb & 1) + (fr & 3)] = (bf16)f2bf(j <= i ? acc[r] * dec : 0.f); }
        }
    }
    __syncthreads();
    if (wave == 0) {
        float T[64];
        int vz = 0; asm volatile("" : "+v"(vz));
        const float* Lz = Ls + vz;
#pragma unroll
        for (int i = 0; i < 64; ++i) {
            float a0 = fmaxf(0.f, 1.f - fabsf((float)(lane - i))), a1 = 0.f, a2 = 0.f, a3 = 0.f;
#pragma unroll
            for (int m4 = 0; m4 < (i + 3) / 4; ++m4) { const f32x4 lv = *(const f32x4*)(Lz + i * 68 + 4 * m4);
                if (4 * m4 < i) a0 -= lv.x * T[4 * m4]; if (4 * m4 + 1 < i) a1 -= lv.y * T[4 * m4 + 1]; if (4 * m4 + 2 < i) a2 -= lv.z * T[4 * m4 + 2]; if (4 * m4 + 3 < i) a3 -= lv.w * T[4 * m4 + 3]; }
            T[i] = (a0 + a1) + (a2 + a3);
            Ts[i * 72 + lane] = (bf16)f2bf(T[i]);
        }
    } else {
        const int t2 = tid - 64;
        bf16* QI = (bf16*)(img + GDN_QI) + (size_t)ch * 8192; bf16* KT = (bf16*)(img + GDN_KT) + (size_t)ch * 8192; float* DV = (float*)(img + GDN_DV) + (size_t)ch * 192;
        for (int it = t2; it < 64 * 16; it += 448) { const int c = it >> 4, pg = it & 15;
            unsigned short e[8];
#pragma unroll
            for (int j = 0; j < 8; ++j) { const int p = pg * 8 + j; e[j] = Qn[c * 136 + (p & ~31) + kperm32(p & 31)]; }
            v4u w; w.x = e[0] | ((unsigned)e[1] << 16); w.y = e[2] | ((unsigned)e[3] << 16); w.z = e[4] | ((unsigned)e[5] << 16); w.w = e[6] | ((unsigned)e[7] << 16);
            *(v4u*)(QI + c * 128 + pg * 8) = w; }
        for (int it = t2; it < 128 * 8; it += 448) { const int d = it >> 3, pg = it & 7;
            unsigned short e[8];
#pragma unroll
            for (int j = 0; j < 8; ++j) { const int p = pg * 8 + j; e[j] = Kn[((p & ~31) + kperm32(p & 31)) * 136 + d]; }
            v4u w; w.x = e[0] | ((unsigned)e[1] << 16); w.y = e[2] | ((unsigned)e[3] << 16); w.z = e[4] | ((unsigned)e[5] << 16); w.w = e[6] | ((unsigned)e[7] << 16);
            *(v4u*)(KT + d * 64 + pg * 8) = w; }
        if (t2 < 64) { DV[t2] = gv[192 + t2]; DV[64 + t2] = expf(gv[128 + 63] - gv[128 + t2]); if (t2 == 0) DV[128] = gv[192 + 63]; }
    }
    __syncthreads();
    {
        bf16x8 tf[4][2];
#pragma unroll
        for (int m = 0; m < 4; ++m)
#pragma unroll
            for (int kk = 0; kk < 2; ++kk) tf[m][kk] = *(const bf16x8*)(Ts + (16 * m + fr) * 72 + 32 * kk + q * 8);
#pragma unroll
        for (int cc = 0; cc < 2; ++cc) { const int ct = 2 * wave + cc;
            const bf16x8 r0 = *(const bf16x8*)(Rt + (16 * ct + fr) * 72 + q * 8), r1 = *(const bf16x8*)(Rt + (16 * ct + fr) * 72 + 32 + q * 8);
#pragma unroll
            for (int m = 0; m < 4; ++m) { f32x4 acc = {0.f, 0.f, 0.f, 0.f}; acc = MFMA16(tf[m][0], r0, acc); acc = MFMA16(tf[m][1], r1, acc);
                if (ct < 8) { v2u w; w.x = pk2(acc[0], acc[1]); w.y = pk2(acc[2], acc[3]); *(v2u*)(img + GDN_UI + (size_t)ch * 16384 + ((ct * 4 + m) * 64 + lane) * 8) = w; }
                else { const int dt = ct - 8; bf16* WI = (bf16*)(img + GDN_WI) + (size_t)ch * 8192;
#pragma unroll
                    for (int r = 0; r < 4; ++r) WI[(16 * m + 4 * q + r) * 128 + 32 * (dt >> 1) + 8 * (fr >> 2) + 4 * (dt & 1) + (fr & 3)] = (bf16)f2bf(-acc[r]); }
            } }
    }
}
__device__ __forceinline__ void gdn_step_math(const unsigned char* b, const float* DV, f32x4 (&S)[8], f32x4 (&vn)[4], f32x4 (&o)[4], int q, int fr) {
        bf16x8 sB[4];
#pragma unroll
        for (int kk = 0; kk < 4; ++kk) sB[kk] = pack_ctiles(S[2 * kk], S[2 * kk + 1]);
#pragma unroll
        for (int m = 0; m < 4; ++m) {
            bf16x8 wf[4], qq[4];
            const unsigned char* wr_ = b + (16 * m + fr) * 272 + q * 16;
#pragma unroll
            for (int kk = 0; kk < 4; ++kk) { wf[kk] = *(const bf16x8*)(wr_ + 64 * kk); qq[kk] = *(const bf16x8*)(wr_ + 17408 + 64 * kk); }
            __builtin_amdgcn_sched_barrier(0);
            f32x4 oi = {0.f, 0.f, 0.f, 0.f};
#pragma unroll
            for (int kk = 0; kk < 4; ++kk) { vn[m] = MFMA16(wf[kk], sB[kk], vn[m]); oi = MFMA16(qq[kk], sB[kk], oi); }
            o[m] = oi * *(const f32x4*)(DV + 16 * m + 4 * q);
        }
        bf16x8 af[6];
#pragma unroll
        for (int m = 0; m < 4; ++m) { const unsigned char* ar = b + 34816 + (16 * m + fr) * 144 + q * 16; af[m] = *(const bf16x8*)(ar); if (m >= 2) af[2 + m] = *(const bf16x8*)(ar + 64); }
        f32x4 ek[4];
#pragma unroll
        for (int m = 0; m < 4; ++m) ek[m] = *(const f32x4*)(DV + 64 + 16 * m + 4 * q);
        const float cdec = DV[128];
        const bf16x8 vb0 = pack_ctiles(vn[0], vn[1]), vb1 = pack_ctiles(vn[2], vn[3]);
        __builtin_amdgcn_sched_barrier(0);
#pragma unroll
        for (int m = 0; m < 4; ++m) { o[m] = MFMA16(af[m], vb0, o[m]); if (m >= 2) o[m] = MFMA16(af[2 + m], vb1, o[m]); }
#pragma unroll
        for (int m = 0; m < 4; ++m) vn[m] = vn[m] * ek[m];
        const bf16x8 xs0 = pack_ctiles(vn[0], vn[1]), xs1 = pack_ctiles(vn[2], vn[3]);
#pragma unroll
        for (int dh = 0; dh < 4; ++dh) {
            bf16x8 kf[2][2];
#pragma unroll
            for (int di = 0; di < 2; ++di) { const unsigned char* kr = b + 44032 + (16 * (2 * dh + di) + fr) * 144 + q * 16; kf[di][0] = *(const bf16x8*)(kr); kf[di][1] = *(const bf16x8*)(kr + 64); }
            __builtin_amdgcn_sched_barrier(0);
#pragma unroll
            for (int di = 0; di < 2; ++di) { const int dt = 2 * dh + di; f32x4 acc = S[dt] * cdec; acc = MFMA16(kf[di][0], xs0, acc); acc = MFMA16(kf[di][1], xs1, acc); S[dt] = acc; }
        }
}
constexpr int GDN_BUF = 2 * 17408 + 9216 + 18432 + 768;
__device__ __forceinline__ void gdn_scan_block(const unsigned char* img, bf16* OA, int h, unsigned char* lds, int tid) {
    const int lane = tid & 63, ws = __builtin_amdgcn_readfirstlane(tid >> 6), q = lane >> 4, fr = lane & 15;
    f32x4 S[8];
#pragma unroll
    for (int i = 0; i < 8; ++i) S[i] = (f32x4){0.f, 0.f, 0.f, 0.f};
    v4u stA[7], stB[7]; v4u scA = {0u, 0u, 0u, 0u}, scB = {0u, 0u, 0u, 0u}; v2u ubA[4], ubB[4];
#define GDN_FETCH(N, st, stc, ub) do { const int ch_ = (N) * 4 + h; \
        st[0] = *(const v4u*)(img + GDN_WI + (size_t)ch_ * 16384 + tid * 16); st[1] = *(const v4u*)(img + GDN_WI + (size_t)ch_ * 16384 + 8192 + tid * 16); \
        st[2] = *(const v4u*)(img + GDN_QI + (size_t)ch_ * 16384 + tid * 16); st[3] = *(const v4u*)(img + GDN_QI + (size_t)ch_ * 16384 + 8192 + tid * 16); \
        st[4] = *(const v4u*)(img + GDN_AT + (size_t)ch_ * 8192 + tid * 16); \
        st[5] = *(const v4u*)(img + GDN_KT + (size_t)ch_ * 16384 + tid * 16); st[6] = *(const v4u*)(img + GDN_KT + (size_t)ch_ * 16384 + 8192 + tid * 16); \
        if (tid < 48) stc = *(const v4u*)(img + GDN_DV + (size_t)ch_ * 768 + tid * 16); \
        _Pragma("unroll") for (int m_ = 0; m_ < 4; ++m_) ub[m_] = *(const v2u*)(img + GDN_UI + (size_t)ch_ * 16384 + ((ws * 4 + m_) * 64 + lane) * 8); } while (0)
#define GDN_PUT(B, st, stc) do { unsigned char* b_ = lds + (B) * GDN_BUF; const int r16 = tid >> 4, c16 = tid & 15, r8 = tid >> 3, c8 = tid & 7; \
        *(v4u*)(b_ + r16 * 272 + c16 * 16) = st[0]; *(v4u*)(b_ + (32 + r16) * 272 + c16 * 16) = st[1]; \
        *(v4u*)(b_ + 17408 + r16 * 272 + c16 * 16) = st[2]; *(v4u*)(b_ + 17408 + (32 + r16) * 272 + c16 * 16) = st[3]; \
        *(v4u*)(b_ + 34816 + r8 * 144 + c8 * 16) = st[4]; \
        *(v4u*)(b_ + 44032 + r8 * 144 + c8 * 16) = st[5]; *(v4u*)(b_ + 44032 + (64 + r8) * 144 + c8 * 16) = st[6]; \
        if (tid < 48) *(v4u*)(b_ + 62464 + tid * 16) = stc; } while (0)
    __syncthreads();
    GDN_FETCH(0, stA, scA, ubA); GDN_FETCH(1, stB, scB, ubB); GDN_PUT(0, stA, scA);
    __syncthreads();
#define GDN_STEP(n, ubc, stf, scf, ubf, stp, scp) do { \
        const unsigned char* b = lds + ((n) & 1) * GDN_BUF; const float* DV = (const float*)(b + 62464); \
        f32x4 vn[4], o[4]; \
        _Pragma("unroll") for (int m = 0; m < 4; ++m) vn[m] = (f32x4){bflo(ubc[m].x), bfhi(ubc[m].x), bflo(ubc[m].y), bfhi(ubc[m].y)}; \
        if ((n) + 2 < NCHUNK) GDN_FETCH((n) + 2, stf, scf, ubf); \
        gdn_step_math(b, DV, S, vn, o, q, fr); \
        _Pragma("unroll") for (int m = 0; m < 4; ++m) _Pragma("unroll") for (int r = 0; r < 4; ++r) OA[(size_t)(64 * (n) + 16 * m + 4 * q + r) * 512 + h * 128 + 16 * ws + fr] = (bf16)f2bf(o[m][r]); \
        if ((n) + 1 < NCHUNK) GDN_PUT(((n) + 1) & 1, stp, scp); \
        asm volatile("s_waitcnt lgkmcnt(0)" ::: "memory"); __builtin_amdgcn_s_barrier(); asm volatile("" ::: "memory"); } while (0)
#pragma unroll 1
    for (int n = 0; n < NCHUNK; n += 2) {
        GDN_STEP(n, ubA, stA, scA, ubA, stB, scB);
        GDN_STEP(n + 1, ubB, stB, scB, ubB, stA, scA);
    }
#undef GDN_STEP
#undef GDN_FETCH
#undef GDN_PUT
}

constexpr int NSA_BUF = 64 * 208 + 64 * 144, NSA_WOFF = 2 * NSA_BUF, NSA_UOFF = NSA_WOFF + 8 * 2048;
__device__ __forceinline__ float col_max4(const f32x4 (&s)[4]) {
    float a = fmaxf(fmaxf(s[0][0], s[0][1]), fmaxf(s[0][2], s[0][3]));
#pragma unroll
    for (int i = 1; i < 4; ++i) a = fmaxf(a, fmaxf(fmaxf(s[i][0], s[i][1]), fmaxf(s[i][2], s[i][3])));
    a = fmaxf(a, __shfl_xor(a, 16)); a = fmaxf(a, __shfl_xor(a, 32)); return a;
}
template <bool WINDOW>
__device__ __forceinline__ void nsa_lds_block(const unsigned char* kb, int pos0, int t, bool colsel, int head, const bf16x8 (&qf)[3],
                                              const LAS float* relb, const LAS int* btab, float& m, float& l, f32x4 (&o)[4], int lane) {
    const int q = lane >> 4, fr = lane & 15;
    const float scale = 0.10206207261596577f;
    f32x4 s[4];
#pragma unroll
    for (int rp = 0; rp < 2; ++rp) {
        bf16x8 kfr[2][3];
#pragma unroll
        for (int ri = 0; ri < 2; ++ri) { const unsigned char* kp = kb + (16 * (2 * rp + ri) + fr) * 208 + q * 16;
#pragma unroll
            for (int kk = 0; kk < 3; ++kk) kfr[ri][kk] = *(const bf16x8*)(kp + 64 * kk); }
        __builtin_amdgcn_sched_barrier(0);
#pragma unroll
        for (int ri = 0; ri < 2; ++ri) { f32x4 acc = {0.f, 0.f, 0.f, 0.f};
#pragma unroll
            for (int kk = 0; kk < 3; ++kk) acc = MFMA16(kfr[ri][kk], qf[kk], acc);
            s[2 * rp + ri] = acc; }
    }
    v2u va[2][4];
#pragma unroll
    for (int dt = 0; dt < 2; ++dt) { const unsigned char* vp = kb + 64 * 208 + (16 * dt + fr) * 144 + q * 8;
        va[dt][0] = *(const v2u*)(vp); va[dt][1] = *(const v2u*)(vp + 32); va[dt][2] = *(const v2u*)(vp + 64); va[dt][3] = *(const v2u*)(vp + 96); }
    __builtin_amdgcn_sched_barrier(0);
    const bool far = !WINDOW && (pos0 + 63 + 128 <= t);
    const float bfar = relb[31 * 8 + head];
#pragma unroll
    for (int rt = 0; rt < 4; ++rt)
#pragma unroll
        for (int r = 0; r < 4; ++r) { const int pos = pos0 + 16 * rt + 4 * q + r, dist = t - pos;
            bool ok = colsel && dist >= 0; if (WINDOW) ok = ok && dist < 512;
            float bias = bfar; if (!far) { const int dd = dist < 0 ? 0 : dist; bias = relb[(dd < 128 ? btab[dd] : 31) * 8 + head]; }
            s[rt][r] = ok ? s[rt][r] * scale + bias : -INFINITY; }
    const float bm = col_max4(s);
    const float mn = fmaxf(m, bm);
    const float corr = (mn == -INFINITY) ? 1.f : __expf(m - mn);
    float ps = 0.f;
#pragma unroll
    for (int rt = 0; rt < 4; ++rt)
#pragma unroll
        for (int r = 0; r < 4; ++r) { const float p = (s[rt][r] == -INFINITY) ? 0.f : __expf(s[rt][r] - mn); s[rt][r] = p; ps += p; }
    ps += __shfl_xor(ps, 16); ps += __shfl_xor(ps, 32);
    l = l * corr + ps; m = mn;
    const bf16x8 pb0 = pack_ctiles(s[0], s[1]), pb1 = pack_ctiles(s[2], s[3]);
    v2u vb[2][4];
#pragma unroll
    for (int dt = 0; dt < 2; ++dt) { const unsigned char* vp = kb + 64 * 208 + (16 * (2 + dt) + fr) * 144 + q * 8;
        vb[dt][0] = *(const v2u*)(vp); vb[dt][1] = *(const v2u*)(vp + 32); vb[dt][2] = *(const v2u*)(vp + 64); vb[dt][3] = *(const v2u*)(vp + 96); }
#pragma unroll
    for (int dt = 0; dt < 2; ++dt) {
        v4u w0; w0.x = va[dt][0].x; w0.y = va[dt][0].y; w0.z = va[dt][1].x; w0.w = va[dt][1].y;
        v4u w1; w1.x = va[dt][2].x; w1.y = va[dt][2].y; w1.z = va[dt][3].x; w1.w = va[dt][3].y;
        f32x4 acc = o[dt] * corr;
        acc = MFMA16(__builtin_bit_cast(bf16x8, w0), pb0, acc); acc = MFMA16(__builtin_bit_cast(bf16x8, w1), pb1, acc);
        o[dt] = acc;
    }
#pragma unroll
    for (int dt = 0; dt < 2; ++dt) {
        v4u w0; w0.x = vb[dt][0].x; w0.y = vb[dt][0].y; w0.z = vb[dt][1].x; w0.w = vb[dt][1].y;
        v4u w1; w1.x = vb[dt][2].x; w1.y = vb[dt][2].y; w1.z = vb[dt][3].x; w1.w = vb[dt][3].y;
        f32x4 acc = o[2 + dt] * corr;
        acc = MFMA16(__builtin_bit_cast(bf16x8, w0), pb0, acc); acc = MFMA16(__builtin_bit_cast(bf16x8, w1), pb1, acc);
        o[2 + dt] = acc;
    }
}
#define NSA_FETCH_KV(KCOL, VT, POS0, sg) do { \
        { const int c_ = tid, r_ = c_ / 12, x_ = c_ % 12; sg[0] = *(const v4u*)(PA + (size_t)((POS0) + r_) * NPA + (KCOL) + g * 160 + x_ * 8); } \
        { const int c_ = tid + 512; if (c_ < 768) { const int r_ = c_ / 12, x_ = c_ % 12; sg[1] = *(const v4u*)(PA + (size_t)((POS0) + r_) * NPA + (KCOL) + g * 160 + x_ * 8); } \
          else { const int v_ = c_ - 768, r_ = v_ >> 3, x_ = v_ & 7; sg[1] = *(const v4u*)((VT) + (size_t)(g * 64 + r_) * SEQ + (POS0) + x_ * 8); } } \
        if (tid < 256) { const int v_ = tid + 256, r_ = v_ >> 3, x_ = v_ & 7; sg[2] = *(const v4u*)((VT) + (size_t)(g * 64 + r_) * SEQ + (POS0) + x_ * 8); } } while (0)
#define NSA_PUT_KV(B, sg) do { unsigned char* b_ = lds + (B) * NSA_BUF; \
        { const int c_ = tid, r_ = c_ / 12, x_ = c_ % 12; *(v4u*)(b_ + r_ * 208 + x_ * 16) = sg[0]; } \
        { const int c_ = tid + 512; if (c_ < 768) { const int r_ = c_ / 12, x_ = c_ % 12; *(v4u*)(b_ + r_ * 208 + x_ * 16) = sg[1]; } \
          else { const int v_ = c_ - 768, r_ = v_ >> 3, x_ = v_ & 7; *(v4u*)(b_ + 64 * 208 + r_ * 144 + x_ * 16) = sg[1]; } } \
        if (tid < 256) { const int v_ = tid + 256, r_ = v_ >> 3, x_ = v_ & 7; *(v4u*)(b_ + 64 * 208 + r_ * 144 + x_ * 16) = sg[2]; } } while (0)
#define NSA_FETCH_C(PR, sg) do { \
        { const int c_ = tid, hl_ = c_ / 384, r_ = (c_ % 384) / 12, x_ = c_ % 12; sg[0] = *(const v4u*)((hl_ ? KCL : KCH) + (size_t)((32 * (PR) + r_) * 2 + g) * 96 + x_ * 8); } \
        { const int c_ = tid + 512; if (c_ < 768) { const int hl_ = c_ / 384, r_ = (c_ % 384) / 12, x_ = c_ % 12; sg[1] = *(const v4u*)((hl_ ? KCL : KCH) + (size_t)((32 * (PR) + r_) * 2 + g) * 96 + x_ * 8); } \
          else { const int v_ = c_ - 768, r_ = v_ >> 2, x_ = v_ & 3; sg[1] = *(const v4u*)(VCT + (size_t)(g * 64 + r_) * 512 + 32 * (PR) + x_ * 8); } } } while (0)
#define NSA_PUT_C(B, sg) do { unsigned char* b_ = lds + (B) * NSA_BUF; \
        { const int c_ = tid, hl_ = c_ / 384, r_ = (c_ % 384) / 12, x_ = c_ % 12; *(v4u*)(b_ + (hl_ * 32 + r_) * 208 + x_ * 16) = sg[0]; } \
        { const int c_ = tid + 512; if (c_ < 768) { const int hl_ = c_ / 384, r_ = (c_ % 384) / 12, x_ = c_ % 12; *(v4u*)(b_ + (hl_ * 32 + r_) * 208 + x_ * 16) = sg[1]; } \
          else { const int v_ = c_ - 768, r_ = v_ >> 2, x_ = v_ & 3; *(v4u*)(b_ + 64 * 208 + r_ * 80 + x_ * 16) = sg[1]; } } } while (0)
#define NSA_PIPELINE(NS, FETCH, PUT, COMPUTE) do { const int ns_ = (NS); \
        FETCH(0, sgA); if (ns_ > 1) FETCH(1, sgB); PUT(0, sgA); __syncthreads(); \
        _Pragma("unroll 1") for (int i_ = 0; i_ < ns_; i_ += 2) { \
            if (i_ + 2 < ns_) FETCH(i_ + 2, sgA); COMPUTE(i_, 0); if (i_ + 1 < ns_) PUT(1, sgB); __syncthreads(); \
            if (i_ + 1 < ns_) { if (i_ + 3 < ns_) FETCH(i_ + 3, sgB); COMPUTE(i_ + 1, 1); if (i_ + 2 < ns_) PUT(0, sgA); } __syncthreads(); \
        } } while (0)
struct NsaCmp { float m, l, M, inv, carry; };
__device__ __forceinline__ void nsa_cmp_pass1(const unsigned char* kb, int pr, int ntile, int ncv, int t, int head, const bf16x8 (&qf)[3], const LAS float* relb, const LAS int* btab, NsaCmp& c, int lane) {
    const int q = lane >> 4, fr = lane & 15; const float scale = 0.10206207261596577f;
#pragma unroll
    for (int u = 0; u < 2; ++u) { const int T = 2 * pr + u;
        if (T < ntile) {
            const unsigned char* kp = kb + (16 * u + fr) * 208 + q * 16;
            bf16x8 kh[3], kl[3];
#pragma unroll
            for (int kk = 0; kk < 3; ++kk) { kh[kk] = *(const bf16x8*)(kp + 64 * kk); kl[kk] = *(const bf16x8*)(kp + 32 * 208 + 64 * kk); }
            __builtin_amdgcn_sched_barrier(0);
            f32x4 acc = {0.f, 0.f, 0.f, 0.f};
#pragma unroll
            for (int kk = 0; kk < 3; ++kk) { acc = MFMA16(kh[kk], qf[kk], acc); acc = MFMA16(kl[kk], qf[kk], acc); }
            float sv[4]; float bm = -INFINITY;
#pragma unroll
            for (int r = 0; r < 4; ++r) { const int n = 16 * T + 4 * q + r; const int dist = t - (16 * n + 31); const int dd = dist < 0 ? 0 : dist;
                sv[r] = (n < ncv) ? acc[r] * scale + relb[(dd < 128 ? btab[dd] : 31) * 8 + head] : -INFINITY; bm = fmaxf(bm, sv[r]); }
            const float mn = fmaxf(c.m, bm);
            if (mn != -INFINITY) { float ps = 0.f;
#pragma unroll
                for (int r = 0; r < 4; ++r) ps += (sv[r] == -INFINITY) ? 0.f : __expf(sv[r] - mn);
                c.l = c.l * __expf(c.m - mn) + ps; c.m = mn; }
        } }
}
__device__ __forceinline__ void nsa_cmp_pass2(const unsigned char* kb, int pr, int ntile, int ncv, int t, int head, const bf16x8 (&qf)[3], const LAS float* relb, const LAS int* btab, NsaCmp& c, f32x4 (&oc)[4], float* imp, int lane) {
    const int q = lane >> 4, fr = lane & 15, tl = fr >> 2, hh = fr & 3; const float scale = 0.10206207261596577f;
    if (2 * pr >= ntile) return;
    f32x4 pt[2];
#pragma unroll
    for (int u = 0; u < 2; ++u) { const int T = 2 * pr + u;
        f32x4 acc = {0.f, 0.f, 0.f, 0.f};
        if (T < ntile) {
            const unsigned char* kp = kb + (16 * u + fr) * 208 + q * 16;
            bf16x8 kh[3], kl[3];
#pragma unroll
            for (int kk = 0; kk < 3; ++kk) { kh[kk] = *(const bf16x8*)(kp + 64 * kk); kl[kk] = *(const bf16x8*)(kp + 32 * 208 + 64 * kk); }
            __builtin_amdgcn_sched_barrier(0);
#pragma unroll
            for (int kk = 0; kk < 3; ++kk) { acc = MFMA16(kh[kk], qf[kk], acc); acc = MFMA16(kl[kk], qf[kk], acc); }
        }
#pragma unroll
        for (int r = 0; r < 4; ++r) { const int n = 16 * T + 4 * q + r; const int dist = t - (16 * n + 31); const int dd = dist < 0 ? 0 : dist;
            const bool ok = (T < ntile) && (n < ncv);
            pt[u][r] = ok ? __expf(acc[r] * scale + relb[(dd < 128 ? btab[dd] : 31) * 8 + head] - c.M) * c.inv : 0.f; }
        const float x3 = pt[u][3];
        float prev = __shfl(x3, (lane + 48) & 63);
        const float nxt = __shfl(x3, 48 + fr);
        if (q == 0) prev = c.carry;
        c.carry = nxt;
        float v = ((pt[u][0] + pt[u][1]) + (pt[u][2] + pt[u][3])) + prev;
        v += __shfl_xor(v, 1); v += __shfl_xor(v, 2);
        if (hh == 0 && T < ntile) imp[tl * 128 + 4 * T + q] = v;
    }
    const bf16x8 pb = pack_ctiles(pt[0], pt[1]);
    v2u va[4][2];
#pragma unroll
    for (int dt = 0; dt < 4; ++dt) { const unsigned char* vp = kb + 64 * 208 + (16 * dt + fr) * 80 + q * 8; va[dt][0] = *(const v2u*)(vp); va[dt][1] = *(const v2u*)(vp + 32); }
    __builtin_amdgcn_sched_barrier(0);
#pragma unroll
    for (int dt = 0; dt < 4; ++dt) { v4u w0; w0.x = va[dt][0].x; w0.y = va[dt][0].y; w0.z = va[dt][1].x; w0.w = va[dt][1].y;
        oc[dt] = MFMA16(__builtin_bit_cast(bf16x8, w0), pb, oc[dt]); }
}
__device__ __forceinline__ void nsa_unit(const bf16* PA, const float* SM, const bf16* KCH, const bf16* KCL, const bf16* VCT, const bf16* VTS, const bf16* VTW,
                                         const LAS float* relb, const LAS int* btab, bf16* OB, int T0, int g, unsigned char* lds, int tid, int abl) {
    const int lane = tid & 63, wave = __builtin_amdgcn_readfirstlane(tid >> 6), q = lane >> 4, fr = lane & 15, tl = fr >> 2, hh = fr & 3;
    const int t0 = T0 + 4 * wave, t = t0 + tl, head = g * 4 + hh;
    v4u sgA[3] = {}, sgB[3] = {};
    bf16x8 qf[3];
#pragma unroll
    for (int kk = 0; kk < 3; ++kk) qf[kk] = *(const bf16x8*)(PA + (size_t)t * NPA + PA_NQ + head * 96 + 32 * kk + q * 8);
    float* imp = (float*)(lds + NSA_WOFF + wave * 2048);
    __syncthreads();
#pragma unroll
    for (int i = 0; i < 8; ++i) imp[lane + 64 * i] = 0.f;
    const int ncv = t >= 31 ? (t - 31) / 16 + 1 : 0;
    const int ncvw = (t0 + 3) >= 31 ? (t0 + 3 - 31) / 16 + 1 : 0;
    const int ncvu = (T0 + 31) >= 31 ? (T0 + 31 - 31) / 16 + 1 : 0;
    const int ntile = (ncvw + 15) >> 4, npair = (ncvu + 31) >> 5;
    f32x4 oc[4];
#pragma unroll
    for (int dt = 0; dt < 4; ++dt) oc[dt] = (f32x4){0.f, 0.f, 0.f, 0.f};
    if (npair > 0) {
        NsaCmp c; c.m = -INFINITY; c.l = 0.f; c.M = 0.f; c.inv = 0.f; c.carry = 0.f;
#define F_C(i, sg) NSA_FETCH_C((i), sg)
#define P_C(b, sg) NSA_PUT_C((b), sg)
#define C_P1(i, b) if (!(abl & 4)) nsa_cmp_pass1(lds + (b) * NSA_BUF, (i), ntile, ncv, t, head, qf, relb, btab, c, lane)
        NSA_PIPELINE(npair, F_C, P_C, C_P1);
        c.M = fmaxf(c.m, __shfl_xor(c.m, 16)); c.M = fmaxf(c.M, __shfl_xor(c.M, 32));
        float lt = (c.m == -INFINITY) ? 0.f : c.l * __expf(c.m - c.M);
        lt += __shfl_xor(lt, 16); lt += __shfl_xor(lt, 32);
        c.inv = lt > 0.f ? 1.f / lt : 0.f;
#define C_P2(i, b) if (!(abl & 4)) nsa_cmp_pass2(lds + (b) * NSA_BUF, (i), ntile, ncv, t, head, qf, relb, btab, c, oc, imp, lane)
        NSA_PIPELINE(npair, F_C, P_C, C_P2);
#undef F_C
#undef P_C
#undef C_P1
#undef C_P2
    }
    LDS_WAIT(); asm volatile("" ::: "memory");
    const int blk_t = T0 >> 6; const int nsel = blk_t + 1 < 16 ? blk_t + 1 : 16;
    unsigned long long msk_lo[4], msk_hi[4];
#pragma unroll
    for (int tk = 0; tk < 4; ++tk) {
        float v0, v1; { const int s0 = lane, s1 = lane + 64;
            v0 = (s0 == 0 || s0 == blk_t || s0 == blk_t - 1) ? INFINITY : (s0 > blk_t ? -INFINITY : imp[tk * 128 + s0]);
            v1 = (s1 == blk_t || s1 == blk_t - 1) ? INFINITY : (s1 > blk_t ? -INFINITY : imp[tk * 128 + s1]); }
        unsigned long long lo = 0ull, hi = 0ull;
#pragma unroll 1
        for (int r = 0; r < nsel; ++r) {
            float bv; int bi;
            if (v0 >= v1) { bv = v0; bi = lane; } else { bv = v1; bi = lane + 64; }
#pragma unroll
            for (int off = 32; off >= 1; off >>= 1) { const float ov = __shfl_xor(bv, off); const int oi = __shfl_xor(bi, off); if (ov > bv || (ov == bv && oi < bi)) { bv = ov; bi = oi; } }
            bi = __builtin_amdgcn_readfirstlane(bi);
            if (bi < 64) lo |= 1ull << bi; else hi |= 1ull << (bi - 64);
            if (bi == lane) v0 = -INFINITY; else if (bi == lane + 64) v1 = -INFINITY;
        }
        msk_lo[tk] = lo; msk_hi[tk] = hi;
    }
    const unsigned long long wlo = (msk_lo[0] | msk_lo[1]) | (msk_lo[2] | msk_lo[3]), whi = (msk_hi[0] | msk_hi[1]) | (msk_hi[2] | msk_hi[3]);
    unsigned char* sel4 = lds + NSA_UOFF + 1024 + wave * 128;
    { const unsigned n0 = (unsigned)(((msk_lo[0] >> lane) & 1ull) | (((msk_lo[1] >> lane) & 1ull) << 1) | (((msk_lo[2] >> lane) & 1ull) << 2) | (((msk_lo[3] >> lane) & 1ull) << 3));
      const unsigned n1 = (unsigned)(((msk_hi[0] >> lane) & 1ull) | (((msk_hi[1] >> lane) & 1ull) << 1) | (((msk_hi[2] >> lane) & 1ull) << 2) | (((msk_hi[3] >> lane) & 1ull) << 3));
      sel4[lane] = (unsigned char)n0; sel4[lane + 64] = (unsigned char)n1; }
    unsigned long long* um = (unsigned long long*)(lds + NSA_UOFF);
    unsigned char* blist = lds + NSA_UOFF + 512;
    if (lane == 0) { um[wave * 2] = wlo; um[wave * 2 + 1] = whi; }
    __syncthreads();
    int nblk;
    {
        unsigned long long ulo = 0ull, uhi = 0ull;
#pragma unroll
        for (int w = 0; w < 8; ++w) { ulo |= um[w * 2]; uhi |= um[w * 2 + 1]; }
        nblk = __builtin_popcountll(ulo) + __builtin_popcountll(uhi);
        if (tid < 128) { const bool in = tid < 64 ? ((ulo >> tid) & 1ull) : ((uhi >> (tid - 64)) & 1ull);
            if (in) { const int rank = tid < 64 ? __builtin_popcountll(ulo & ((1ull << tid) - 1ull)) : __builtin_popcountll(ulo) + __builtin_popcountll(uhi & ((1ull << (tid - 64)) - 1ull));
                blist[rank] = (unsigned char)tid; } }
        nblk = __builtin_amdgcn_readfirstlane(nblk);
    }
    __syncthreads();
    f32x4 os[4]; float ms = -INFINITY, ls = 0.f;
#pragma unroll
    for (int dt = 0; dt < 4; ++dt) os[dt] = (f32x4){0.f, 0.f, 0.f, 0.f};
#define F_S(i, sg) do { if (!(abl & 8)) { const int sb_ = blist[(i)]; NSA_FETCH_KV(PA_KS, VTS, 64 * sb_, sg); } } while (0)
#define P_S(b, sg) NSA_PUT_KV((b), sg)
#define C_S(i, b) do { const int cur_ = __builtin_amdgcn_readfirstlane((int)blist[(i)]); const unsigned s4_ = __builtin_amdgcn_readfirstlane((unsigned)sel4[cur_]); \
        if (s4_ && !(abl & 1)) nsa_lds_block<false>(lds + (b) * NSA_BUF, 64 * cur_, t, (s4_ >> tl) & 1u, head, qf, relb, btab, ms, ls, os, lane); } while (0)
    NSA_PIPELINE(nblk, F_S, P_S, C_S);
#undef F_S
#undef P_S
#undef C_S
    f32x4 ow[4]; float mw = -INFINITY, lw = 0.f;
#pragma unroll
    for (int dt = 0; dt < 4; ++dt) ow[dt] = (f32x4){0.f, 0.f, 0.f, 0.f};
    const int wb0 = (T0 - 511) < 0 ? 0 : (T0 - 511) >> 6, wb1 = (T0 + 31) >> 6;
#define F_W(i, sg) NSA_FETCH_KV(PA_KW, VTW, 64 * (wb0 + (i)), sg)
#define P_W(b, sg) NSA_PUT_KV((b), sg)
#define C_W(i, b) do { const int bi_ = wb0 + (i); if (64 * bi_ + 63 >= t0 - 511 && 64 * bi_ <= t0 + 3 && !(abl & 2)) \
        nsa_lds_block<true>(lds + (b) * NSA_BUF, 64 * bi_, t, true, head, qf, relb, btab, mw, lw, ow, lane); } while (0)
    NSA_PIPELINE(wb1 - wb0 + 1, F_W, P_W, C_W);
#undef F_W
#undef P_W
#undef C_W
    const float* gl = SM + (size_t)t * 64 + 8 + head * 3;
    const float gc = sigmoidf_(gl[0]), gs = sigmoidf_(gl[1]) / ls, gw = sigmoidf_(gl[2]) / lw;
#pragma unroll
    for (int dt = 0; dt < 4; ++dt) { const f32x4 o = oc[dt] * gc + os[dt] * gs + ow[dt] * gw;
        v2u w; w.x = pk2(o[0], o[1]); w.y = pk2(o[2], o[3]);
        *(v2u*)(OB + (size_t)t * 512 + head * 64 + 16 * dt + 4 * q) = w; }
    asm volatile("" ::: "memory");
}
__device__ __forceinline__ void nsa_vt_item(const bf16* PA, bf16* VTS, bf16* VTW, int item, unsigned short* wl, int lane) {
    const int chunk = item >> 2, g = (item >> 1) & 1, which = item & 1;
    const int kcol = which ? PA_KW : PA_KS; bf16* VT = which ? VTW : VTS;
    for (int i = 0; i < 8; ++i) { const int tt = i * 8 + (lane >> 3), c8 = lane & 7;
        const v4u x = *(const v4u*)(PA + (size_t)(chunk * 64 + tt) * NPA + kcol + g * 160 + 96 + c8 * 8);
        unsigned* d = (unsigned*)(wl + tt * 66 + c8 * 8); d[0] = x.x; d[1] = x.y; d[2] = x.z; d[3] = x.w; }
    LDS_WAIT(); asm volatile("" ::: "memory");
    for (int i = 0; i < 8; ++i) { const int dv = i * 8 + (lane >> 3), c8 = lane & 7;
        unsigned short e[8];
#pragma unroll
        for (int j = 0; j < 8; ++j) e[j] = wl[(c8 * 8 + j) * 66 + dv];
        v4u w; w.x = e[0] | ((unsigned)e[1] << 16); w.y = e[2] | ((unsigned)e[3] << 16); w.z = e[4] | ((unsigned)e[5] << 16); w.w = e[6] | ((unsigned)e[7] << 16);
        *(v4u*)(VT + (size_t)(g * 64 + dv) * SEQ + chunk * 64 + c8 * 8) = w; }
    LDS_WAIT(); asm volatile("" ::: "memory");
}

constexpr size_t CMP_KCF = 0, CMP_VCF = 3328 * 1024, CMP_H1K = 5632 * 1024, CMP_H1V = 6144 * 1024;
constexpr size_t CW_W1K = 0, CW_W1V = 1536 * 1024, CW_BPART = 2560 * 1024, CW_BIAS = CW_BPART + 2 * 16 * 256 * 4;
constexpr size_t CMP_PART = 8 * 1024 * 1024;
template <int ND>
__device__ __forceinline__ void cmp_layer2(const float* hrow, const float* w2, int nd_total, float (&acc)[ND]) {
#pragma unroll
    for (int i = 0; i < ND; ++i) acc[i] = 0.f;
#pragma unroll 4
    for (int j = 0; j < 256; ++j) {
        const float hv = hrow[j];
        const f32x4* wp = (const f32x4*)(w2 + (size_t)j * nd_total);
#pragma unroll
        for (int i4 = 0; i4 < ND / 4; ++i4) { const f32x4 wv = wp[i4]; acc[4 * i4] += hv * wv.x; acc[4 * i4 + 1] += hv * wv.y; acc[4 * i4 + 2] += hv * wv.z; acc[4 * i4 + 3] += hv * wv.w; }
    }
}

constexpr int PH_PER_LAYER = 22, NPHASES = DEPTH * PH_PER_LAYER;
#ifndef PROBE_ABL
#define PROBE_ABL 0
#endif
enum { K_CONV = 0, K_F1, K_GF32, K_ROWS, K_M1, K_M2, K_M3, K_M4, K_M5, K_M2B };
constexpr size_t ALPHA_OFF = 276 * MiB;
static_assert(ALPHA_OFF + GLA_BYTES <= 290 * MiB && WS_WGU + GLA_VBYTES <= WS_WD && WS_QKV + GDN_BYTES <= WS_KCMP, "gla/gdn images");
__global__ void __launch_bounds__(NTHR, 2) mk_fwd(Args args) {
    extern __shared__ __attribute__((aligned(16))) unsigned char lds[];
    LAS unsigned char* ldsl = (LAS unsigned char*)lds;
    {
        const int tid = threadIdx.x;
        for (int u = tid; u < (LDS_BYTES - LDSCTL_OFF) / 4; u += NTHR) ((LAS unsigned*)(ldsl + LDSCTL_OFF))[u] = 0u;
        __syncthreads();
        LAS int* btab = (LAS int*)(ldsl + BTAB_OFF);
        if (tid < 128) { int b = tid; if (tid >= 16) { const float v = logf((float)tid / 16.f) / 2.0794415416798357f * 16.f; b = 16 + (int)v; if (b > 31) b = 31; } btab[tid] = b; }
        if (tid < 256) ((LAS float*)(ldsl + RELB_OFF))[tid] = args.in[I_RELB][tid];
        __syncthreads();
    }
#if MK_ONE_LAUNCH
    XcdBarrier bar = xcd_barrier_post((unsigned*)(args.ws + WS_CTL) + CW_BAR, (volatile LAS unsigned*)(ldsl + MISC_OFF) + 8);
#endif
#pragma unroll 1
    for (int pc = args.ph_lo; pc < args.ph_hi; ++pc) {
        const unsigned pe = args.prog[pc];
        const int kind = pe & 15, sub = (pe >> 4) & 1, b = (pe >> 5) & 1, l = (pe >> 6) & 1, pmode = (pe >> 8) & 3; const bool mixer = (pe >> 7) & 1;
        unsigned char* ws = args.ws;
        int tid_ = threadIdx.x; asm volatile("" : "+v"(tid_));
        const int tid = tid_, lane = tid & 63, wave = __builtin_amdgcn_readfirstlane(tid >> 6);
        const int G = gridDim.x, bx = blockIdx.x;
        const int vcu = (G % 8 == 0) ? (bx % 8) * (G / 8) + bx / 8 : bx;
        const int gw = vcu * NWAVES + wave, NGW = G * NWAVES;
        switch (kind) {
        case K_CONV: {
            bf16* WGU = (bf16*)(ws + WS_WGU); bf16* WD = (bf16*)(ws + WS_WD); bf16* WIN = (bf16*)(ws + WS_WIN); bf16* WB = (bf16*)(ws + WS_WB); bf16* WO = (bf16*)(ws + WS_WO);
            LAS float* scr = (LAS float*)(ldsl + wave * 16384);
            const float* w_gu = args.in[sub ? I_F2GU : I_F1GU] + (size_t)l * DM * 2 * DFF;
            const float* w_dn = args.in[sub ? I_F2D : I_F1D] + (size_t)l * DFF * DM;
            constexpr int I_GU = (DM / 64) * (2 * DFF / 32), I_DN = (DFF / 64) * (DM / 32), I_IN = (DM / 64) * ((DIN_SRC + 31) / 32), I_BR = (512 / 64) * (DM / 32), I_OUT = (DM / 64) * (DM / 32);
            const int nitems = I_GU + I_DN + (sub == 0 ? I_IN + 3 * I_BR + I_OUT : 0);
            for (int it = gw; it < nitems; it += NGW) {
                int r = it;
                if (r < I_GU) { transpose_item(w_gu, DM, 2 * DFF, WGU, scr, r, lane, MapGU()); continue; } r -= I_GU;
                if (r < I_DN) { transpose_item(w_dn, DFF, DM, WD, scr, r, lane, MapId()); continue; } r -= I_DN;
                if (r < I_IN) { transpose_item(args.in[I_WIN] + (size_t)l * DM * DIN_SRC, DM, DIN_SRC, WIN, scr, r, lane, MapWin()); continue; } r -= I_IN;
                if (r < 3 * I_BR) { const int br = r / I_BR; transpose_item(args.in[I_WBG + br] + (size_t)l * 512 * DM, 512, DM, WB + (size_t)br * 512 * 1024, scr, r % I_BR, lane, MapId()); continue; } r -= 3 * I_BR;
                transpose_item(args.in[I_WOUT] + (size_t)l * DM * DM, DM, DM, WO, scr, r, lane, MapId());
            }
            if (sub == 0) { for (int i = gw * 64 + lane; i < 16 * DM / 2; i += NGW * 64) ((unsigned*)(WIN + (size_t)(PA_SM + 48) * DM))[i] = 0u; }
            if (l == 0 && sub == 0) { const float* n_pre = args.in[I_F1PRE]; bf16* XN = (bf16*)(ws + WS_XN);
                for (int m = gw; m < MTOK; m += NGW) row_pass(args.in[I_X] + (size_t)m * DM, nullptr, nullptr, 0.f, nullptr, n_pre, XN + (size_t)m * DM, lane); }
        } break;
        case K_F1: {
            pg8::Gemm g{(const bf16*)(ws + WS_XN), (const bf16*)(ws + WS_WGU), MTOK, 2 * DFF, DM, DM, DM}; pg8::StaticOrder S; S.init(MTOK, 2 * DFF, G, bx); pg8::EpiSwiglu E{(bf16*)(ws + WS_H), DFF};
            pg8::gemm_phase<pg8::EpiSwiglu, pg8::StaticOrder, true, true>(ldsl, g, S, E);
        } break;
        case K_GF32: {
            pg8::Gemm g; pg8::EpiF32 E; pg8::StaticOrder S;
            if (mixer) { g = pg8::Gemm{(const bf16*)(ws + WS_MG), (const bf16*)(ws + WS_WO), SEQ, DM, DM, DM, DM}; E = pg8::EpiF32{(float*)(ws + WS_YB), DM}; S.init(SEQ, DM, G, bx); }
            else { g = pg8::Gemm{(const bf16*)(ws + WS_H), (const bf16*)(ws + WS_WD), MTOK, DM, DFF, DFF, DFF}; E = pg8::EpiF32{(float*)(ws + WS_Y), DM}; S.init(MTOK, DM, G, bx); }
            pg8::gemm_phase<pg8::EpiF32, pg8::StaticOrder, true, true>(ldsl, g, S, E);
        } break;
        case K_ROWS: {
            float* xres = args.out; bf16* XN = (bf16*)(ws + WS_XN);
            if (mixer) {
                const float* YB = (const float*)(ws + WS_YB);
                for (int m = gw; m < SEQ; m += NGW) { const size_t r = (size_t)b * SEQ + m;
                    row_pass(xres + r * DM, YB + (size_t)m * DM, args.in[I_MPOST] + l * DM, 1.0f, xres + r * DM, args.in[I_F2PRE] + l * DM, XN + r * DM, lane); }
            } else {
                const float* Y = (const float*)(ws + WS_Y);
                const float* n_post = args.in[sub ? I_F2POST : I_F1POST] + l * DM;
                const float* xin = (l == 0 && sub == 0) ? args.in[I_X] : xres;
                const float* wnext = sub == 0 ? args.in[I_MPRE] + l * DM : (l + 1 < DEPTH ? args.in[I_F1PRE] + (l + 1) * DM : nullptr);
                for (int m = gw; m < MTOK; m += NGW) row_pass(xin + (size_t)m * DM, Y + (size_t)m * DM, n_post, 0.5f, xres + (size_t)m * DM, wnext, wnext ? XN + (size_t)m * DM : nullptr, lane);
                if (sub == 0) {
                    LAS float* scr = (LAS float*)(ldsl + wave * 16384);
                    const float* w1k = args.in[I_W1K] + (size_t)l * 3072 * 256; const float* w1v = args.in[I_W1V] + (size_t)l * 2048 * 256;
                    for (int it = gw; it < 48 * 8 + 32 * 8; it += NGW) {
                        if (it < 384) transpose_item(w1k, 3072, 256, (bf16*)(ws + WS_WD + CW_W1K), scr, it, lane, MapId());
                        else transpose_item(w1v, 2048, 256, (bf16*)(ws + WS_WD + CW_W1V), scr, it - 384, lane, MapId()); }
                    if (bx < 32) { const int which = bx >> 4, part = bx & 15, j = tid & 255, hf = tid >> 8;
                        const int per = which ? 128 : 192, i0 = part * per + hf * (per / 2);
                        const float* pe = which ? args.in[I_PEV] + l * 32 * 64 : args.in[I_PEK] + l * 32 * 96; const float* w1 = which ? w1v : w1k;
                        float a = 0.f;
                        for (int i = i0; i < i0 + per / 2; ++i) a += pe[i] * w1[(size_t)i * 256 + j];
                        float* red = (float*)lds; __syncthreads(); red[tid] = a; __syncthreads();
                        if (tid < 256) ((float*)(ws + WS_WD + CW_BPART))[(which * 16 + part) * 256 + tid] = red[tid] + red[tid + 256];
                    }
                }
            }
        } break;
        case K_M1: {
            pg8::Gemm g{(const bf16*)(ws + WS_XN) + (size_t)b * SEQ * DM, (const bf16*)(ws + WS_WIN), SEQ, NIN, DM, DM, DM}; pg8::StaticOrder S; S.init(SEQ, NIN, G, bx);
            pg8::EpiWin E{(bf16*)(ws + WS_A), (float*)(ws + WS_SM), (bf16*)(ws + WS_G), (bf16*)(ws + WS_O + CMP_KCF), (bf16*)(ws + WS_O + CMP_VCF)};
            if (bx == 1) { bf16* KCF = (bf16*)(ws + WS_O + CMP_KCF); bf16* VCF = (bf16*)(ws + WS_O + CMP_VCF);
                for (int i = tid; i < 768; i += NTHR) ((unsigned*)(KCF + (size_t)2 * SEQ * 96))[i] = 0u; for (int i = tid; i < 512; i += NTHR) ((unsigned*)(VCF + (size_t)2 * SEQ * 64))[i] = 0u; }
            pg8::gemm_phase<pg8::EpiWin, pg8::StaticOrder, true, true>(ldsl, g, S, E);
        } break;
        case K_M2: {
            const bf16* PA = (const bf16*)(ws + WS_A); const float* SM = (const float*)(ws + WS_SM);
            if (bx == 0) { const int which = tid >> 8, j = tid & 255; float a = 0.f; const float* bp = (const float*)(ws + WS_WD + CW_BPART) + which * 16 * 256 + j;
                for (int p = 0; p < 16; ++p) a += bp[p * 256];
                ((float*)(ws + WS_WD + CW_BIAS))[which * 256 + j] = a; }
            if (bx < 32) {
                const int kv = bx >> 4, pm = (bx >> 2) & 3, ks = bx & 3;
                pg8::Gemm g = kv ? pg8::Gemm{(const bf16*)(ws + WS_O + CMP_VCF) + ks * 512, (const bf16*)(ws + WS_WD + CW_W1V) + ks * 512, 1024, 256, 512, 1024, 2048}
                                 : pg8::Gemm{(const bf16*)(ws + WS_O + CMP_KCF) + ks * 768, (const bf16*)(ws + WS_WD + CW_W1K) + ks * 768, 1024, 256, 768, 1536, 3072};
                pg8::OneTile S{pm, 0}; pg8::EpiF32 E{(float*)(ws + WS_O + CMP_PART) + ((size_t)kv * 4 + ks) * 1024 * 256, 256};
                pg8::gemm_phase<pg8::EpiF32, pg8::OneTile, false, true>(ldsl, g, S, E);
                __syncthreads();
            }
            for (int it = gw; it < NCHUNK * 4; it += NGW) nsa_vt_item(PA, (bf16*)(ws + WS_VTS), (bf16*)(ws + WS_VTW), it, (unsigned short*)(lds + wave * 16384), lane);
            for (int it = bx; it < NCHUNK * 4; it += G)
                gla_prep_item(PA, SM, args.in[I_GGW] + l * 16 * 256, args.in[I_GGB] + l * 256, ws + ALPHA_OFF, ws + WS_WGU, it >> 2, it & 3, (float*)lds, tid);
        } break;
        case K_M2B: {
            if (bx < 32) {
                const int kv = bx >> 4, rg = bx & 15;
                float* Hs = (float*)lds;
                const float* part = (const float*)(ws + WS_O + CMP_PART) + (size_t)kv * 4 * 1024 * 256; const float* bias = (const float*)(ws + WS_WD + CW_BIAS) + kv * 256;
                __syncthreads();
                for (int i = tid; i < 64 * 64; i += NTHR) { const int r = i >> 6, c4 = (i & 63) * 4; const size_t o = (size_t)(rg * 64 + r) * 256 + c4;
                    f32x4 v = *(const f32x4*)(part + o) + *(const f32x4*)(part + 262144 + o) + *(const f32x4*)(part + 2 * 262144 + o) + *(const f32x4*)(part + 3 * 262144 + o) + *(const f32x4*)(bias + c4);
#pragma unroll
                    for (int e = 0; e < 4; ++e) v[e] = gelu_tanhf_(v[e]);
                    *(f32x4*)(Hs + r * 260 + c4) = v; }
                __syncthreads();
                const int r = tid >> 3, dg = tid & 7, row = rg * 64 + r, gg = row >> 9, n = row & 511;
                if (kv == 0) { float acc[12]; cmp_layer2<12>(Hs + r * 260, args.in[I_W2K] + l * 256 * 96 + dg * 12, 96, acc);
                    if (n < 511) { bf16* KCH = (bf16*)(ws + WS_KCMP) + (size_t)(n * 2 + gg) * 96 + dg * 12; bf16* KCL = (bf16*)(ws + WS_KCL) + (size_t)(n * 2 + gg) * 96 + dg * 12;
#pragma unroll
                        for (int i = 0; i < 12; ++i) { const unsigned hi = f2bf(acc[i]); KCH[i] = (bf16)hi; KCL[i] = (bf16)f2bf(acc[i] - __uint_as_float(hi << 16)); } } }
                else { float acc[8]; cmp_layer2<8>(Hs + r * 260, args.in[I_W2V] + l * 256 * 64 + dg * 8, 64, acc);
                    if (n < 511) { bf16* VCT = (bf16*)(ws + WS_VCT) + (size_t)(gg * 64 + dg * 8) * 512 + n;
#pragma unroll
                        for (int i = 0; i < 8; ++i) VCT[(size_t)i * 512] = (bf16)f2bf(acc[i]); } }
                if (bx == 0) { if (tid < 192) { ((bf16*)(ws + WS_KCMP))[511 * 192 + tid] = 0; ((bf16*)(ws + WS_KCL))[511 * 192 + tid] = 0; } if (tid < 128) ((bf16*)(ws + WS_VCT))[tid * 512 + 511] = 0; }
            } else {
                const bf16* PA = (const bf16*)(ws + WS_A); const float* SM = (const float*)(ws + WS_SM);
                for (int it = bx - 32; it < NCHUNK * 4; it += G - 32)
                    gdn_prep_chunk(PA, SM, args.in[I_CONVW] + l * 4 * 1536, args.in[I_ALOG] + l * 4, args.in[I_DTB] + l * 4, ws + WS_QKV, it >> 2, it & 3, lds, tid);
            }
        } break;
        case K_M3: {
            const bf16* PA = (const bf16*)(ws + WS_A); bf16* OB3 = (bf16*)(ws + WS_O);
            float* wl = (float*)(lds + wave * 16384);
            if (bx < 4) { if (pmode == 0 || pmode == 1) gdn_scan_block(ws + WS_QKV, OB3, bx, lds, tid); }
            else if (bx < 8) { if (pmode == 0 || pmode == 2) gla_scan_block(ws + ALPHA_OFF, ws + WS_WGU, OB3 + 2 * (size_t)SEQ * 512, bx - 4, lds, tid); }
            else if (pmode == 0 || pmode == 3) { const LAS int* btab = (const LAS int*)(ldsl + BTAB_OFF); const LAS float* relb = (const LAS float*)(ldsl + RELB_OFF);
                unsigned* qctr = (unsigned*)(ws + WS_CTL) + CW_Q + 64 * (l * 2 + b + 4 * pmode);
                volatile unsigned* qw = (volatile unsigned*)(lds + NSA_UOFF + 256);
                for (;;) {
                    __syncthreads();
                    if (tid == 0) *qw = __hip_atomic_fetch_add(qctr, 1u, __ATOMIC_RELAXED, __HIP_MEMORY_SCOPE_AGENT);
                    __syncthreads();
                    const unsigned u = *qw;
                    if (u >= (unsigned)(SEQ / 32 * 2)) break;
                    nsa_unit(PA, (const float*)(ws + WS_SM), (const bf16*)(ws + WS_KCMP), (const bf16*)(ws + WS_KCL), (const bf16*)(ws + WS_VCT), (const bf16*)(ws + WS_VTS), (const bf16*)(ws + WS_VTW),
                             relb, btab, pmode == 3 ? (bf16*)(ws + WS_QKV) : OB3 + (size_t)SEQ * 512, SEQ - 32 - 32 * (int)(u >> 1), (int)(u & 1), lds, tid, pmode == 3 ? PROBE_ABL : 0);
                } }
        } break;
        case K_M4: {
            for (int it = gw; it < SEQ * 4; it += NGW) out_norm_item((bf16*)(ws + WS_O), (const bf16*)(ws + WS_A), PA_GZ, args.in[I_GDNNW] + l * 128, it >> 2, it & 3, lane);
            for (int it = gw; it < SEQ * 4; it += NGW) out_norm_item((bf16*)(ws + WS_O) + 2 * (size_t)SEQ * 512, (const bf16*)(ws + WS_A), PA_LR, args.in[I_GLANW] + l * 128, it >> 2, it & 3, lane);
        } break;
        case K_M5: {
#pragma unroll 1
            for (int br = 0; br < 3; ++br) {
                pg8::StaticOrder S; S.init(SEQ, DM, G, bx);
                pg8::Gemm g{(const bf16*)(ws + WS_O) + (size_t)br * SEQ * 512, (const bf16*)(ws + WS_WB) + (size_t)br * 512 * 1024, SEQ, DM, 512, 512, 512};
                pg8::EpiMerge E{(const bf16*)(ws + WS_G) + br * 1024, (float*)(ws + WS_RMW), (bf16*)(ws + WS_MG), br};
                pg8::gemm_phase<pg8::EpiMerge, pg8::StaticOrder, true, true>(ldsl, g, S, E);
            }
        } break;
        default: break;
        }
#if MK_ONE_LAUNCH
        if (pc + 1 < args.ph_hi) xcd_barrier(bar);
#endif
    }
}

extern "C" void kernel_launch(void* const* d_in, const int* in_sizes, int n_in, void* d_out, int out_size, void* d_ws, size_t ws_size, hipStream_t stream) {
    static int grid = 0;
    if (grid == 0) {
        if (n_in != 30 || out_size != MTOK * DM || ws_size < 292 * MiB) { fprintf(stderr, "kernel_launch: unexpected shapes (n_in %d out %d ws %zu)\n", n_in, out_size, ws_size); grid = -1; return; }
        int dev = 0, cus = 0, per_cu = 0;
        if (hipGetDevice(&dev) != hipSuccess || hipDeviceGetAttribute(&cus, hipDeviceAttributeMultiprocessorCount, dev) != hipSuccess) { grid = -1; return; }
        if (hipFuncSetAttribute((const void*)mk_fwd, hipFuncAttributeMaxDynamicSharedMemorySize, LDS_BYTES) != hipSuccess) { fprintf(stderr, "kernel_launch: hipFuncSetAttribute failed\n"); grid = -1; return; }
        if (hipOccupancyMaxActiveBlocksPerMultiprocessor(&per_cu, (const void*)mk_fwd, NTHR, LDS_BYTES) != hipSuccess || per_cu < 1) { fprintf(stderr, "kernel_launch: occupancy query says %d blocks per CU\n", per_cu); grid = -1; (void)hipGetLastError(); return; }
        (void)hipGetLastError();
        grid = cus;
    }
    if (grid < 0) return;
    (void)hipMemsetAsync((char*)d_ws + WS_CTL, 0, CTL_ZERO_BYTES, stream);
    Args a{};
    for (int i = 0; i < 30; ++i) a.in[i] = (const float*)d_in[i];
    a.out = (float*)d_out; a.ws = (unsigned char*)d_ws;
    int np = 0;
#ifndef PROBE_KIND
#define PROBE_KIND -1
#endif
    auto push = [&](int kind, int sub, int b, int l, int mixer) { const int reps = (kind == PROBE_KIND) ? 2 : 1; for (int r = 0; r < reps; ++r) a.prog[np++] = (unsigned short)(kind | sub << 4 | b << 5 | l << 6 | mixer << 7);
#ifdef PROBE_M3MODE
        if (kind == K_M3) a.prog[np++] = (unsigned short)(kind | sub << 4 | b << 5 | l << 6 | mixer << 7 | PROBE_M3MODE << 8);
#endif
    };
    for (int l = 0; l < DEPTH; ++l) {
        push(K_CONV, 0, 0, l, 0); push(K_F1, 0, 0, l, 0); push(K_GF32, 0, 0, l, 0); push(K_ROWS, 0, 0, l, 0);
        for (int b = 0; b < NBATCH; ++b) { push(K_M1, 0, b, l, 1); push(K_M2, 0, b, l, 1); push(K_M2B, 0, b, l, 1); push(K_M3, 0, b, l, 1); push(K_M4, 0, b, l, 1); push(K_M5, 0, b, l, 1); push(K_GF32, 0, b, l, 1); push(K_ROWS, 0, b, l, 1); }
        push(K_CONV, 1, 0, l, 0); push(K_F1, 1, 0, l, 0); push(K_GF32, 1, 0, l, 0); push(K_ROWS, 1, 0, l, 0);
    }
    const int NPH = np;
#if MK_ONE_LAUNCH
    a.ph_lo = 0; a.ph_hi = NPH;
    hipLaunchKernelGGL(mk_fwd, dim3(grid), dim3(NTHR), LDS_BYTES, stream, a);
#else
    for (int p = 0; p < NPH; ++p) { a.ph_lo = p; a.ph_hi = p + 1; hipLaunchKernelGGL(mk_fwd, dim3(grid), dim3(NTHR), LDS_BYTES, stream, a); }
#endif
}
```

Before: 5.329 ms.

## Split GDN scan into loader/compute waves, rework NSA softmax and top-k

Changes several unrelated things at once. The GDN scan now gives half the waves the job of loading the next chunk into LDS while the other half each process two column tiles, with output written directly. The NSA branch moves to base-2 exponentials by pre-scaling the relative bias and score scale, drops the -inf checks, adds a fast path for far-away blocks, and replaces iterative argmax top-k with a ballot-based radix threshold select. The merge GEMM epilogue batches its global loads, and kernel args are read through the kernarg pointer. These risk register pressure, tie-order changes in top-k, and small numerical differences.

```diff
diff --git a/kernel.hip b/kernel.hip
--- a/kernel.hip
+++ b/kernel.hip
@@ -134,19 +134,27 @@
 #pragma unroll
         for (int ai = 0; ai < 2; ++ai)
 #pragma unroll
-            for (int m = 0; m < 4; ++m) { const size_t row = (size_t)(row0 + ai * HALF + m * 16);
+          for (int mp = 0; mp < 2; ++mp) {
+            u32x2 gw[2][2][2]; f32x4 rv[2][2][2];
+#pragma unroll
+            for (int mi = 0; mi < 2; ++mi) { const size_t row = (size_t)(row0 + ai * HALF + (2 * mp + mi) * 16); const bf16_t* gp = G + row * 3072 + col0; const float* rp = RMW + row * 1024 + col0;
 #pragma unroll
                 for (int bj = 0; bj < 2; ++bj)
 #pragma unroll
-                    for (int n = 0; n < 2; ++n) { const int c = col0 + bj * HALF + n * 16;
-                        const u32x2 gw = *(const u32x2*)(G + row * 3072 + c);
-                        f32x4 v = acc[ai][bj][m][n]; v[0] *= bflo(gw.x); v[1] *= bfhi(gw.x); v[2] *= bflo(gw.y); v[3] *= bfhi(gw.y);
-                        float* r = RMW + row * 1024 + c;
-                        if (STEP == 0) *(f32x4*)r = v;
-                        else if (STEP == 1) *(f32x4*)r = *(const f32x4*)r + v;
-                        else { v = *(const f32x4*)r + v; u32x2 w; w.x = cvt_pk_bf16(v[0], v[1]); w.y = cvt_pk_bf16(v[2], v[3]); *(u32x2*)(MG + row * 1024 + c) = w; }
-                    }
-            }
+                    for (int n = 0; n < 2; ++n) { gw[mi][bj][n] = *(const u32x2*)(gp + bj * HALF + n * 16); if (STEP != 0) rv[mi][bj][n] = *(const f32x4*)(rp + bj * HALF + n * 16); } }
+#pragma unroll
+            for (int mi = 0; mi < 2; ++mi) { const int m = 2 * mp + mi; const size_t row = (size_t)(row0 + ai * HALF + m * 16);
+#pragma unroll
+                for (int bj = 0; bj < 2; ++bj)
+#pragma unroll
+                    for (int n = 0; n < 2; ++n) { const int c = col0 + bj * HALF + n * 16; const u32x2 g2 = gw[mi][bj][n];
+                        f32x4 v = acc[ai][bj][m][n]; v[0] *= bflo(g2.x); v[1] *= bfhi(g2.x); v[2] *= bflo(g2.y); v[3] *= bfhi(g2.y);
+                        if (STEP != 0) v = v + rv[mi][bj][n];
+                        if (STEP != 2) *(f32x4*)(RMW + row * 1024 + c) = v;
+                        else { u32x2 w; w.x = cvt_pk_bf16(v[0], v[1]); w.y = cvt_pk_bf16(v[2], v[3]); *(u32x2*)(MG + row * 1024 + c) = w; }
+                    } }
+            asm volatile("" ::: "memory");
+        }
     }
 };
 
@@ -706,86 +714,123 @@
             } }
     }
 }
-__device__ __forceinline__ void gdn_step_math(const unsigned char* b, const float* DV, f32x4 (&S)[8], f32x4 (&vn)[4], f32x4 (&o)[4], int q, int fr) {
-        bf16x8 sB[4];
-#pragma unroll
-        for (int kk = 0; kk < 4; ++kk) sB[kk] = pack_ctiles(S[2 * kk], S[2 * kk + 1]);
-#pragma unroll
-        for (int m = 0; m < 4; ++m) {
-            bf16x8 wf[4], qq[4];
-            const unsigned char* wr_ = b + (16 * m + fr) * 272 + q * 16;
-#pragma unroll
-            for (int kk = 0; kk < 4; ++kk) { wf[kk] = *(const bf16x8*)(wr_ + 64 * kk); qq[kk] = *(const bf16x8*)(wr_ + 17408 + 64 * kk); }
-            __builtin_amdgcn_sched_barrier(0);
+__device__ __forceinline__ void gdn_step_math2(const unsigned char* b, const float* DV, f32x4 (&S)[2][8], f32x4 (&vn)[2][4], bf16* Orow, int wv, int q, int fr) {
+    bf16x8 sB[2][4];
+#pragma unroll
+    for (int c = 0; c < 2; ++c)
+#pragma unroll
+        for (int kk = 0; kk < 4; ++kk) sB[c][kk] = pack_ctiles(S[c][2 * kk], S[c][2 * kk + 1]);
+#pragma unroll
+    for (int m = 0; m < 4; ++m) {
+        bf16x8 wf[4];
+        const unsigned char* wr_ = b + (16 * m + fr) * 272 + q * 16;
+#pragma unroll
+        for (int kk = 0; kk < 4; ++kk) wf[kk] = *(const bf16x8*)(wr_ + 64 * kk);
+        __builtin_amdgcn_sched_barrier(0);
+#pragma unroll
+        for (int kk = 0; kk < 4; ++kk) { vn[0][m] = MFMA16(wf[kk], sB[0][kk], vn[0][m]); vn[1][m] = MFMA16(wf[kk], sB[1][kk], vn[1][m]); }
+    }
+    bf16x8 vb[2][2];
+#pragma unroll
+    for (int c = 0; c < 2; ++c) { vb[c][0] = pack_ctiles(vn[c][0], vn[c][1]); vb[c][1] = pack_ctiles(vn[c][2], vn[c][3]); }
+#pragma unroll
+    for (int m = 0; m < 4; ++m) {
+        bf16x8 qq[4], af[2];
+        const unsigned char* wr_ = b + 17408 + (16 * m + fr) * 272 + q * 16; const unsigned char* ar = b + 34816 + (16 * m + fr) * 144 + q * 16;
+#pragma unroll
+        for (int kk = 0; kk < 4; ++kk) qq[kk] = *(const bf16x8*)(wr_ + 64 * kk);
+        af[0] = *(const bf16x8*)(ar); if (m >= 2) af[1] = *(const bf16x8*)(ar + 64);
+        const f32x4 eg = *(const f32x4*)(DV + 16 * m + 4 * q);
+        __builtin_amdgcn_sched_barrier(0);
+#pragma unroll
+        for (int c = 0; c < 2; ++c) {
             f32x4 oi = {0.f, 0.f, 0.f, 0.f};
 #pragma unroll
-            for (int kk = 0; kk < 4; ++kk) { vn[m] = MFMA16(wf[kk], sB[kk], vn[m]); oi = MFMA16(qq[kk], sB[kk], oi); }
-            o[m] = oi * *(const f32x4*)(DV + 16 * m + 4 * q);
+            for (int kk = 0; kk < 4; ++kk) oi = MFMA16(qq[kk], sB[c][kk], oi);
+            oi = oi * eg;
+            oi = MFMA16(af[0], vb[c][0], oi); if (m >= 2) oi = MFMA16(af[1], vb[c][1], oi);
+#pragma unroll
+            for (int r = 0; r < 4; ++r) Orow[(size_t)(16 * m + 4 * q + r) * 512 + 16 * (wv + 4 * c) + fr] = (bf16)f2bf(oi[r]);
         }
-        bf16x8 af[6];
-#pragma unroll
-        for (int m = 0; m < 4; ++m) { const unsigned char* ar = b + 34816 + (16 * m + fr) * 144 + q * 16; af[m] = *(const bf16x8*)(ar); if (m >= 2) af[2 + m] = *(const bf16x8*)(ar + 64); }
-        f32x4 ek[4];
-#pragma unroll
-        for (int m = 0; m < 4; ++m) ek[m] = *(const f32x4*)(DV + 64 + 16 * m + 4 * q);
-        const float cdec = DV[128];
-        const bf16x8 vb0 = pack_ctiles(vn[0], vn[1]), vb1 = pack_ctiles(vn[2], vn[3]);
+    }
+    bf16x8 xs[2][2];
+#pragma unroll
+    for (int c = 0; c < 2; ++c) {
+#pragma unroll
+        for (int m = 0; m < 4; ++m) vn[c][m] = vn[c][m] * *(const f32x4*)(DV + 64 + 16 * m + 4 * q);
+        xs[c][0] = pack_ctiles(vn[c][0], vn[c][1]); xs[c][1] = pack_ctiles(vn[c][2], vn[c][3]); }
+    const float cdec = DV[128];
+#pragma unroll
+    for (int dh = 0; dh < 4; ++dh) {
+        bf16x8 kf[2][2];
+#pragma unroll
+        for (int di = 0; di < 2; ++di) { const unsigned char* kr = b + 44032 + (16 * (2 * dh + di) + fr) * 144 + q * 16; kf[di][0] = *(const bf16x8*)(kr); kf[di][1] = *(const bf16x8*)(kr + 64); }
         __builtin_amdgcn_sched_barrier(0);
 #pragma unroll
-        for (int m = 0; m < 4; ++m) { o[m] = MFMA16(af[m], vb0, o[m]); if (m >= 2) o[m] = MFMA16(af[2 + m], vb1, o[m]); }
-#pragma unroll
-        for (int m = 0; m < 4; ++m) vn[m] = vn[m] * ek[m];
-        const bf16x8 xs0 = pack_ctiles(vn[0], vn[1]), xs1 = pack_ctiles(vn[2], vn[3]);
-#pragma unroll
-        for (int dh = 0; dh < 4; ++dh) {
-            bf16x8 kf[2][2];
-#pragma unroll
-            for (int di = 0; di < 2; ++di) { const unsigned char* kr = b + 44032 + (16 * (2 * dh + di) + fr) * 144 + q * 16; kf[di][0] = *(const bf16x8*)(kr); kf[di][1] = *(const bf16x8*)(kr + 64); }
-            __builtin_amdgcn_sched_barrier(0);
-#pragma unroll
-            for (int di = 0; di < 2; ++di) { const int dt = 2 * dh + di; f32x4 acc = S[dt] * cdec; acc = MFMA16(kf[di][0], xs0, acc); acc = MFMA16(kf[di][1], xs1, acc); S[dt] = acc; }
-        }
+        for (int di = 0; di < 2; ++di) { const int dt = 2 * dh + di;
+#pragma unroll
+            for (int c = 0; c < 2; ++c) { f32x4 acc = S[c][dt] * cdec; acc = MFMA16(kf[di][0], xs[c][0], acc); acc = MFMA16(kf[di][1], xs[c][1], acc); S[c][dt] = acc; } }
+    }
 }
 constexpr int GDN_BUF = 2 * 17408 + 9216 + 18432 + 768;
 __device__ __forceinline__ void gdn_scan_block(const unsigned char* img, bf16* OA, int h, unsigned char* lds, int tid) {
-    const int lane = tid & 63, ws = __builtin_amdgcn_readfirstlane(tid >> 6), q = lane >> 4, fr = lane & 15;
-    f32x4 S[8];
-#pragma unroll
-    for (int i = 0; i < 8; ++i) S[i] = (f32x4){0.f, 0.f, 0.f, 0.f};
-    v4u stA[7], stB[7]; v4u scA = {0u, 0u, 0u, 0u}, scB = {0u, 0u, 0u, 0u}; v2u ubA[4], ubB[4];
-#define GDN_FETCH(N, st, stc, ub) do { const int ch_ = (N) * 4 + h; \
-        st[0] = *(const v4u*)(img + GDN_WI + (size_t)ch_ * 16384 + tid * 16); st[1] = *(const v4u*)(img + GDN_WI + (size_t)ch_ * 16384 + 8192 + tid * 16); \
-        st[2] = *(const v4u*)(img + GDN_QI + (size_t)ch_ * 16384 + tid * 16); st[3] = *(const v4u*)(img + GDN_QI + (size_t)ch_ * 16384 + 8192 + tid * 16); \
-        st[4] = *(const v4u*)(img + GDN_AT + (size_t)ch_ * 8192 + tid * 16); \
-        st[5] = *(const v4u*)(img + GDN_KT + (size_t)ch_ * 16384 + tid * 16); st[6] = *(const v4u*)(img + GDN_KT + (size_t)ch_ * 16384 + 8192 + tid * 16); \
-        if (tid < 48) stc = *(const v4u*)(img + GDN_DV + (size_t)ch_ * 768 + tid * 16); \
-        _Pragma("unroll") for (int m_ = 0; m_ < 4; ++m_) ub[m_] = *(const v2u*)(img + GDN_UI + (size_t)ch_ * 16384 + ((ws * 4 + m_) * 64 + lane) * 8); } while (0)
-#define GDN_PUT(B, st, stc) do { unsigned char* b_ = lds + (B) * GDN_BUF; const int r16 = tid >> 4, c16 = tid & 15, r8 = tid >> 3, c8 = tid & 7; \
-        *(v4u*)(b_ + r16 * 272 + c16 * 16) = st[0]; *(v4u*)(b_ + (32 + r16) * 272 + c16 * 16) = st[1]; \
-        *(v4u*)(b_ + 17408 + r16 * 272 + c16 * 16) = st[2]; *(v4u*)(b_ + 17408 + (32 + r16) * 272 + c16 * 16) = st[3]; \
-        *(v4u*)(b_ + 34816 + r8 * 144 + c8 * 16) = st[4]; \
-        *(v4u*)(b_ + 44032 + r8 * 144 + c8 * 16) = st[5]; *(v4u*)(b_ + 44032 + (64 + r8) * 144 + c8 * 16) = st[6]; \
-        if (tid < 48) *(v4u*)(b_ + 62464 + tid * 16) = stc; } while (0)
-    __syncthreads();
-    GDN_FETCH(0, stA, scA, ubA); GDN_FETCH(1, stB, scB, ubB); GDN_PUT(0, stA, scA);
-    __syncthreads();
-#define GDN_STEP(n, ubc, stf, scf, ubf, stp, scp) do { \
-        const unsigned char* b = lds + ((n) & 1) * GDN_BUF; const float* DV = (const float*)(b + 62464); \
-        f32x4 vn[4], o[4]; \
-        _Pragma("unroll") for (int m = 0; m < 4; ++m) vn[m] = (f32x4){bflo(ubc[m].x), bfhi(ubc[m].x), bflo(ubc[m].y), bfhi(ubc[m].y)}; \
-        if ((n) + 2 < NCHUNK) GDN_FETCH((n) + 2, stf, scf, ubf); \
-        gdn_step_math(b, DV, S, vn, o, q, fr); \
-        _Pragma("unroll") for (int m = 0; m < 4; ++m) _Pragma("unroll") for (int r = 0; r < 4; ++r) OA[(size_t)(64 * (n) + 16 * m + 4 * q + r) * 512 + h * 128 + 16 * ws + fr] = (bf16)f2bf(o[m][r]); \
-        if ((n) + 1 < NCHUNK) GDN_PUT(((n) + 1) & 1, stp, scp); \
-        asm volatile("s_waitcnt lgkmcnt(0)" ::: "memory"); __builtin_amdgcn_s_barrier(); asm volatile("" ::: "memory"); } while (0)
+    const int lane = tid & 63, wv = __builtin_amdgcn_readfirstlane(tid >> 6), q = lane >> 4, fr = lane & 15;
+#define GDN_BAR() do { asm volatile("s_waitcnt lgkmcnt(0)" ::: "memory"); __builtin_amdgcn_s_barrier(); asm volatile("" ::: "memory"); } while (0)
+    __syncthreads();
+    if (wv >= 4) {
+        const int lt = tid - 256;
+        v4u stA[14], stB[14]; v4u scA = {0u, 0u, 0u, 0u}, scB = {0u, 0u, 0u, 0u};
+#define GDN_LFETCH(N, st, stc) do { const int ch_ = (N) * 4 + h; \
+        _Pragma("unroll") for (int i_ = 0; i_ < 4; ++i_) { st[i_] = *(const v4u*)(img + GDN_WI + (size_t)ch_ * 16384 + (lt + 256 * i_) * 16); st[4 + i_] = *(const v4u*)(img + GDN_QI + (size_t)ch_ * 16384 + (lt + 256 * i_) * 16); \
+            st[10 + i_] = *(const v4u*)(img + GDN_KT + (size_t)ch_ * 16384 + (lt + 256 * i_) * 16); } \
+        st[8] = *(const v4u*)(img + GDN_AT + (size_t)ch_ * 8192 + lt * 16); st[9] = *(const v4u*)(img + GDN_AT + (size_t)ch_ * 8192 + (lt + 256) * 16); \
+        if (lt < 48) stc = *(const v4u*)(img + GDN_DV + (size_t)ch_ * 768 + lt * 16); } while (0)
+#define GDN_LPUT(B, st, stc) do { unsigned char* b_ = lds + (B) * GDN_BUF; \
+        _Pragma("unroll") for (int i_ = 0; i_ < 4; ++i_) { const int p16 = lt + 256 * i_; \
+            *(v4u*)(b_ + (p16 >> 4) * 272 + (p16 & 15) * 16) = st[i_]; *(v4u*)(b_ + 17408 + (p16 >> 4) * 272 + (p16 & 15) * 16) = st[4 + i_]; \
+            *(v4u*)(b_ + 44032 + (p16 >> 3) * 144 + (p16 & 7) * 16) = st[10 + i_]; } \
+        *(v4u*)(b_ + 34816 + (lt >> 3) * 144 + (lt & 7) * 16) = st[8]; *(v4u*)(b_ + 34816 + ((lt + 256) >> 3) * 144 + (lt & 7) * 16) = st[9]; \
+        if (lt < 48) *(v4u*)(b_ + 62464 + lt * 16) = stc; } while (0)
+        GDN_LFETCH(0, stA, scA); GDN_LFETCH(1, stB, scB); GDN_LPUT(0, stA, scA);
+        GDN_BAR();
 #pragma unroll 1
-    for (int n = 0; n < NCHUNK; n += 2) {
-        GDN_STEP(n, ubA, stA, scA, ubA, stB, scB);
-        GDN_STEP(n + 1, ubB, stB, scB, ubB, stA, scA);
-    }
-#undef GDN_STEP
-#undef GDN_FETCH
-#undef GDN_PUT
+        for (int n = 0; n < NCHUNK; n += 2) {
+            if (n + 2 < NCHUNK) GDN_LFETCH(n + 2, stA, scA);
+            GDN_LPUT(1, stB, scB);
+            GDN_BAR();
+            if (n + 3 < NCHUNK) GDN_LFETCH(n + 3, stB, scB);
+            if (n + 2 < NCHUNK) GDN_LPUT(0, stA, scA);
+            GDN_BAR();
+        }
+#undef GDN_LFETCH
+#undef GDN_LPUT
+    } else {
+        f32x4 S[2][8];
+#pragma unroll
+        for (int c = 0; c < 2; ++c)
+#pragma unroll
+            for (int i = 0; i < 8; ++i) S[c][i] = (f32x4){0.f, 0.f, 0.f, 0.f};
+        v2u ub[2][4];
+        const GAS unsigned char* ubase = (const GAS unsigned char*)(img + GDN_UI + (size_t)h * 16384 + (wv * 256 + lane) * 8);
+#define GDN_UFETCH(N) do { const GAS unsigned char* p_ = ubase + (size_t)(N) * 65536; asm volatile("" : "+v"(p_)); _Pragma("unroll") for (int c_ = 0; c_ < 2; ++c_) _Pragma("unroll") for (int m_ = 0; m_ < 4; ++m_) \
+        ub[c_][m_] = *(const GAS v2u*)(p_ + c_ * 8192 + m_ * 512); } while (0)
+        GDN_UFETCH(0);
+        GDN_BAR();
+#pragma unroll 1
+        for (int n = 0; n < NCHUNK; ++n) {
+            const unsigned char* b = lds + (n & 1) * GDN_BUF; const float* DV = (const float*)(b + 62464);
+            f32x4 vn[2][4];
+#pragma unroll
+            for (int c = 0; c < 2; ++c)
+#pragma unroll
+                for (int m = 0; m < 4; ++m) vn[c][m] = (f32x4){bflo(ub[c][m].x), bfhi(ub[c][m].x), bflo(ub[c][m].y), bfhi(ub[c][m].y)};
+            if (n + 1 < NCHUNK) GDN_UFETCH(n + 1);
+            gdn_step_math2(b, DV, S, vn, OA + (size_t)(64 * n) * 512 + h * 128, wv, q, fr);
+            GDN_BAR();
+        }
+#undef GDN_UFETCH
+    }
+#undef GDN_BAR
 }
 
 constexpr int NSA_BUF = 64 * 208 + 64 * 144, NSA_WOFF = 2 * NSA_BUF, NSA_UOFF = NSA_WOFF + 8 * 2048;
@@ -795,11 +840,11 @@
     for (int i = 1; i < 4; ++i) a = fmaxf(a, fmaxf(fmaxf(s[i][0], s[i][1]), fmaxf(s[i][2], s[i][3])));
     a = fmaxf(a, __shfl_xor(a, 16)); a = fmaxf(a, __shfl_xor(a, 32)); return a;
 }
+constexpr float NSA_SC2 = 0.10206207261596577f * 1.4426950408889634f, NSA_MASK = -1.0e30f;
 template <bool WINDOW>
-__device__ __forceinline__ void nsa_lds_block(const unsigned char* kb, int pos0, int t, bool colsel, int head, const bf16x8 (&qf)[3],
+__device__ __forceinline__ void nsa_lds_block(const unsigned char* kb, int pos0, int t, int t0, bool colsel, int head, const bf16x8 (&qf)[3],
                                               const LAS float* relb, const LAS int* btab, float& m, float& l, f32x4 (&o)[4], int lane) {
     const int q = lane >> 4, fr = lane & 15;
-    const float scale = 0.10206207261596577f;
     f32x4 s[4];
 #pragma unroll
     for (int rp = 0; rp < 2; ++rp) {
@@ -820,23 +865,31 @@
     for (int dt = 0; dt < 2; ++dt) { const unsigned char* vp = kb + 64 * 208 + (16 * dt + fr) * 144 + q * 8;
         va[dt][0] = *(const v2u*)(vp); va[dt][1] = *(const v2u*)(vp + 32); va[dt][2] = *(const v2u*)(vp + 64); va[dt][3] = *(const v2u*)(vp + 96); }
     __builtin_amdgcn_sched_barrier(0);
-    const bool far = !WINDOW && (pos0 + 63 + 128 <= t);
     const float bfar = relb[31 * 8 + head];
-#pragma unroll
-    for (int rt = 0; rt < 4; ++rt)
-#pragma unroll
-        for (int r = 0; r < 4; ++r) { const int pos = pos0 + 16 * rt + 4 * q + r, dist = t - pos;
-            bool ok = colsel && dist >= 0; if (WINDOW) ok = ok && dist < 512;
-            float bias = bfar; if (!far) { const int dd = dist < 0 ? 0 : dist; bias = relb[(dd < 128 ? btab[dd] : 31) * 8 + head]; }
-            s[rt][r] = ok ? s[rt][r] * scale + bias : -INFINITY; }
+    const bool fast = (pos0 + 63 + 128 <= t0) && (!WINDOW || pos0 >= t0 + 3 - 511);
+    if (fast) {
+        const float bc = colsel ? bfar : NSA_MASK;
+#pragma unroll
+        for (int rt = 0; rt < 4; ++rt)
+#pragma unroll
+            for (int r = 0; r < 4; ++r) s[rt][r] = colsel ? s[rt][r] * NSA_SC2 + bc : NSA_MASK;
+    } else {
+#pragma unroll
+        for (int rt = 0; rt < 4; ++rt)
+#pragma unroll
+            for (int r = 0; r < 4; ++r) { const int pos = pos0 + 16 * rt + 4 * q + r, dist = t - pos;
+                bool ok = colsel && dist >= 0; if (WINDOW) ok = ok && dist < 512;
+                const int dd = dist < 0 ? 0 : dist; const float bias = relb[(dd < 128 ? btab[dd] : 31) * 8 + head];
+                s[rt][r] = ok ? s[rt][r] * NSA_SC2 + bias : NSA_MASK; }
+    }
     const float bm = col_max4(s);
     const float mn = fmaxf(m, bm);
-    const float corr = (mn == -INFINITY) ? 1.f : __expf(m - mn);
+    const float corr = __builtin_amdgcn_exp2f(m - mn);
     float ps = 0.f;
 #pragma unroll
     for (int rt = 0; rt < 4; ++rt)
 #pragma unroll
-        for (int r = 0; r < 4; ++r) { const float p = (s[rt][r] == -INFINITY) ? 0.f : __expf(s[rt][r] - mn); s[rt][r] = p; ps += p; }
+        for (int r = 0; r < 4; ++r) { const float p = __builtin_amdgcn_exp2f(s[rt][r] - mn); s[rt][r] = p; ps += p; }
     ps += __shfl_xor(ps, 16); ps += __shfl_xor(ps, 32);
     l = l * corr + ps; m = mn;
     const bf16x8 pb0 = pack_ctiles(s[0], s[1]), pb1 = pack_ctiles(s[2], s[3]);
@@ -886,50 +939,50 @@
             if (i_ + 1 < ns_) { if (i_ + 3 < ns_) FETCH(i_ + 3, sgB); COMPUTE(i_ + 1, 1); if (i_ + 2 < ns_) PUT(0, sgA); } __syncthreads(); \
         } } while (0)
 struct NsaCmp { float m, l, M, inv, carry; };
-__device__ __forceinline__ void nsa_cmp_pass1(const unsigned char* kb, int pr, int ntile, int ncv, int t, int head, const bf16x8 (&qf)[3], const LAS float* relb, const LAS int* btab, NsaCmp& c, int lane) {
-    const int q = lane >> 4, fr = lane & 15; const float scale = 0.10206207261596577f;
+__device__ __forceinline__ float nsa_cmp_score(float acc, int n, int ncv, int t, int head, const LAS float* relb, const LAS int* btab) {
+    const int dist = t - (16 * n + 31); const int dd = dist < 0 ? 0 : dist;
+    return (n < ncv) ? acc * NSA_SC2 + relb[(dd < 128 ? btab[dd] : 31) * 8 + head] : NSA_MASK;
+}
+__device__ __forceinline__ void nsa_cmp_tile(const unsigned char* kb, int u, int T, int ncv, int t, int t0, int head, const bf16x8 (&qf)[3], const LAS float* relb, const LAS int* btab, float (&sv)[4], int lane) {
+    const int q = lane >> 4, fr = lane & 15;
+    const unsigned char* kp = kb + (16 * u + fr) * 208 + q * 16;
+    bf16x8 kh[3], kl[3];
+#pragma unroll
+    for (int kk = 0; kk < 3; ++kk) { kh[kk] = *(const bf16x8*)(kp + 64 * kk); kl[kk] = *(const bf16x8*)(kp + 32 * 208 + 64 * kk); }
+    __builtin_amdgcn_sched_barrier(0);
+    f32x4 acc = {0.f, 0.f, 0.f, 0.f};
+#pragma unroll
+    for (int kk = 0; kk < 3; ++kk) { acc = MFMA16(kh[kk], qf[kk], acc); acc = MFMA16(kl[kk], qf[kk], acc); }
+    const int nlast = 16 * T + 15;
+    if (16 * nlast + 31 + 128 <= t0) {
+        const float bfar = relb[31 * 8 + head];
+#pragma unroll
+        for (int r = 0; r < 4; ++r) sv[r] = acc[r] * NSA_SC2 + bfar;
+    } else {
+#pragma unroll
+        for (int r = 0; r < 4; ++r) sv[r] = nsa_cmp_score(acc[r], 16 * T + 4 * q + r, ncv, t, head, relb, btab);
+    }
+}
+__device__ __forceinline__ void nsa_cmp_pass1(const unsigned char* kb, int pr, int ntile, int ncv, int t, int t0, int head, const bf16x8 (&qf)[3], const LAS float* relb, const LAS int* btab, NsaCmp& c, int lane) {
 #pragma unroll
     for (int u = 0; u < 2; ++u) { const int T = 2 * pr + u;
         if (T < ntile) {
-            const unsigned char* kp = kb + (16 * u + fr) * 208 + q * 16;
-            bf16x8 kh[3], kl[3];
-#pragma unroll
-            for (int kk = 0; kk < 3; ++kk) { kh[kk] = *(const bf16x8*)(kp + 64 * kk); kl[kk] = *(const bf16x8*)(kp + 32 * 208 + 64 * kk); }
-            __builtin_amdgcn_sched_barrier(0);
-            f32x4 acc = {0.f, 0.f, 0.f, 0.f};
-#pragma unroll
-            for (int kk = 0; kk < 3; ++kk) { acc = MFMA16(kh[kk], qf[kk], acc); acc = MFMA16(kl[kk], qf[kk], acc); }
-            float sv[4]; float bm = -INFINITY;
-#pragma unroll
-            for (int r = 0; r < 4; ++r) { const int n = 16 * T + 4 * q + r; const int dist = t - (16 * n + 31); const int dd = dist < 0 ? 0 : dist;
-                sv[r] = (n < ncv) ? acc[r] * scale + relb[(dd < 128 ? btab[dd] : 31) * 8 + head] : -INFINITY; bm = fmaxf(bm, sv[r]); }
-            const float mn = fmaxf(c.m, bm);
-            if (mn != -INFINITY) { float ps = 0.f;
-#pragma unroll
-                for (int r = 0; r < 4; ++r) ps += (sv[r] == -INFINITY) ? 0.f : __expf(sv[r] - mn);
-                c.l = c.l * __expf(c.m - mn) + ps; c.m = mn; }
+            float sv[4]; nsa_cmp_tile(kb, u, T, ncv, t, t0, head, qf, relb, btab, sv, lane);
+            const float mn = fmaxf(c.m, fmaxf(fmaxf(sv[0], sv[1]), fmaxf(sv[2], sv[3])));
+            const float ps = (__builtin_amdgcn_exp2f(sv[0] - mn) + __builtin_amdgcn_exp2f(sv[1] - mn)) + (__builtin_amdgcn_exp2f(sv[2] - mn) + __builtin_amdgcn_exp2f(sv[3] - mn));
+            c.l = c.l * __builtin_amdgcn_exp2f(c.m - mn) + ps; c.m = mn;
         } }
 }
-__device__ __forceinline__ void nsa_cmp_pass2(const unsigned char* kb, int pr, int ntile, int ncv, int t, int head, const bf16x8 (&qf)[3], const LAS float* relb, const LAS int* btab, NsaCmp& c, f32x4 (&oc)[4], float* imp, int lane) {
-    const int q = lane >> 4, fr = lane & 15, tl = fr >> 2, hh = fr & 3; const float scale = 0.10206207261596577f;
+__device__ __forceinline__ void nsa_cmp_pass2(const unsigned char* kb, int pr, int ntile, int ncv, int t, int t0, int head, const bf16x8 (&qf)[3], const LAS float* relb, const LAS int* btab, NsaCmp& c, f32x4 (&oc)[4], float* imp, int lane) {
+    const int q = lane >> 4, fr = lane & 15, tl = fr >> 2, hh = fr & 3;
     if (2 * pr >= ntile) return;
     f32x4 pt[2];
 #pragma unroll
     for (int u = 0; u < 2; ++u) { const int T = 2 * pr + u;
-        f32x4 acc = {0.f, 0.f, 0.f, 0.f};
-        if (T < ntile) {
-            const unsigned char* kp = kb + (16 * u + fr) * 208 + q * 16;
-            bf16x8 kh[3], kl[3];
-#pragma unroll
-            for (int kk = 0; kk < 3; ++kk) { kh[kk] = *(const bf16x8*)(kp + 64 * kk); kl[kk] = *(const bf16x8*)(kp + 32 * 208 + 64 * kk); }
-            __builtin_amdgcn_sched_barrier(0);
-#pragma unroll
-            for (int kk = 0; kk < 3; ++kk) { acc = MFMA16(kh[kk], qf[kk], acc); acc = MFMA16(kl[kk], qf[kk], acc); }
-        }
-#pragma unroll
-        for (int r = 0; r < 4; ++r) { const int n = 16 * T + 4 * q + r; const int dist = t - (16 * n + 31); const int dd = dist < 0 ? 0 : dist;
-            const bool ok = (T < ntile) && (n < ncv);
-            pt[u][r] = ok ? __expf(acc[r] * scale + relb[(dd < 128 ? btab[dd] : 31) * 8 + head] - c.M) * c.inv : 0.f; }
+        float sv[4] = {NSA_MASK, NSA_MASK, NSA_MASK, NSA_MASK};
+        if (T < ntile) nsa_cmp_tile(kb, u, T, ncv, t, t0, head, qf, relb, btab, sv, lane);
+#pragma unroll
+        for (int r = 0; r < 4; ++r) pt[u][r] = (sv[r] > -1.0e29f) ? __builtin_amdgcn_exp2f(sv[r] - c.M) * c.inv : 0.f;
         const float x3 = pt[u][3];
         float prev = __shfl(x3, (lane + 48) & 63);
         const float nxt = __shfl(x3, 48 + fr);
@@ -968,16 +1021,16 @@
 #pragma unroll
     for (int dt = 0; dt < 4; ++dt) oc[dt] = (f32x4){0.f, 0.f, 0.f, 0.f};
     if (npair > 0) {
-        NsaCmp c; c.m = -INFINITY; c.l = 0.f; c.M = 0.f; c.inv = 0.f; c.carry = 0.f;
+        NsaCmp c; c.m = NSA_MASK; c.l = 0.f; c.M = 0.f; c.inv = 0.f; c.carry = 0.f;
 #define F_C(i, sg) NSA_FETCH_C((i), sg)
 #define P_C(b, sg) NSA_PUT_C((b), sg)
-#define C_P1(i, b) if (!(abl & 4)) nsa_cmp_pass1(lds + (b) * NSA_BUF, (i), ntile, ncv, t, head, qf, relb, btab, c, lane)
+#define C_P1(i, b) if (!(abl & 4)) nsa_cmp_pass1(lds + (b) * NSA_BUF, (i), ntile, ncv, t, t0, head, qf, relb, btab, c, lane)
         NSA_PIPELINE(npair, F_C, P_C, C_P1);
         c.M = fmaxf(c.m, __shfl_xor(c.m, 16)); c.M = fmaxf(c.M, __shfl_xor(c.M, 32));
-        float lt = (c.m == -INFINITY) ? 0.f : c.l * __expf(c.m - c.M);
+        float lt = c.l * __builtin_amdgcn_exp2f(c.m - c.M);
         lt += __shfl_xor(lt, 16); lt += __shfl_xor(lt, 32);
         c.inv = lt > 0.f ? 1.f / lt : 0.f;
-#define C_P2(i, b) if (!(abl & 4)) nsa_cmp_pass2(lds + (b) * NSA_BUF, (i), ntile, ncv, t, head, qf, relb, btab, c, oc, imp, lane)
+#define C_P2(i, b) if (!(abl & 4)) nsa_cmp_pass2(lds + (b) * NSA_BUF, (i), ntile, ncv, t, t0, head, qf, relb, btab, c, oc, imp, lane)
         NSA_PIPELINE(npair, F_C, P_C, C_P2);
 #undef F_C
 #undef P_C
@@ -989,21 +1042,20 @@
     unsigned long long msk_lo[4], msk_hi[4];
 #pragma unroll
     for (int tk = 0; tk < 4; ++tk) {
-        float v0, v1; { const int s0 = lane, s1 = lane + 64;
-            v0 = (s0 == 0 || s0 == blk_t || s0 == blk_t - 1) ? INFINITY : (s0 > blk_t ? -INFINITY : imp[tk * 128 + s0]);
-            v1 = (s1 == blk_t || s1 == blk_t - 1) ? INFINITY : (s1 > blk_t ? -INFINITY : imp[tk * 128 + s1]); }
-        unsigned long long lo = 0ull, hi = 0ull;
+        unsigned k0, k1; { const int s0 = lane, s1 = lane + 64;
+            k0 = (s0 == 0 || s0 == blk_t || s0 == blk_t - 1) ? 0xffffffffu : (s0 > blk_t ? 0u : __float_as_uint(imp[tk * 128 + s0]) + 1u);
+            k1 = (s1 == blk_t || s1 == blk_t - 1) ? 0xffffffffu : (s1 > blk_t ? 0u : __float_as_uint(imp[tk * 128 + s1]) + 1u); }
+        unsigned th = 0u;
 #pragma unroll 1
-        for (int r = 0; r < nsel; ++r) {
-            float bv; int bi;
-            if (v0 >= v1) { bv = v0; bi = lane; } else { bv = v1; bi = lane + 64; }
-#pragma unroll
-            for (int off = 32; off >= 1; off >>= 1) { const float ov = __shfl_xor(bv, off); const int oi = __shfl_xor(bi, off); if (ov > bv || (ov == bv && oi < bi)) { bv = ov; bi = oi; } }
-            bi = __builtin_amdgcn_readfirstlane(bi);
-            if (bi < 64) lo |= 1ull << bi; else hi |= 1ull << (bi - 64);
-            if (bi == lane) v0 = -INFINITY; else if (bi == lane + 64) v1 = -INFINITY;
-        }
-        msk_lo[tk] = lo; msk_hi[tk] = hi;
+        for (int bit = 31; bit >= 0; --bit) { const unsigned cand = th | (1u << bit);
+            const int cnt = __builtin_popcountll(__ballot(k0 >= cand)) + __builtin_popcountll(__ballot(k1 >= cand));
+            if (cnt >= nsel) th = cand; }
+        const unsigned long long g0 = __ballot(k0 > th), g1 = __ballot(k1 > th), e0 = __ballot(k0 == th), e1 = __ballot(k1 == th);
+        int need = nsel - (__builtin_popcountll(g0) + __builtin_popcountll(g1));
+        unsigned long long t0m = 0ull, t1m = 0ull;
+        { unsigned long long r = e0; while (need > 0 && r) { const unsigned long long low = r & (~r + 1ull); t0m |= low; r ^= low; --need; } }
+        { unsigned long long r = e1; while (need > 0 && r) { const unsigned long long low = r & (~r + 1ull); t1m |= low; r ^= low; --need; } }
+        msk_lo[tk] = g0 | t0m; msk_hi[tk] = g1 | t1m;
     }
     const unsigned long long wlo = (msk_lo[0] | msk_lo[1]) | (msk_lo[2] | msk_lo[3]), whi = (msk_hi[0] | msk_hi[1]) | (msk_hi[2] | msk_hi[3]);
     unsigned char* sel4 = lds + NSA_UOFF + 1024 + wave * 128;
@@ -1026,25 +1078,25 @@
         nblk = __builtin_amdgcn_readfirstlane(nblk);
     }
     __syncthreads();
-    f32x4 os[4]; float ms = -INFINITY, ls = 0.f;
+    f32x4 os[4]; float ms = NSA_MASK, ls = 0.f;
 #pragma unroll
     for (int dt = 0; dt < 4; ++dt) os[dt] = (f32x4){0.f, 0.f, 0.f, 0.f};
 #define F_S(i, sg) do { if (!(abl & 8)) { const int sb_ = blist[(i)]; NSA_FETCH_KV(PA_KS, VTS, 64 * sb_, sg); } } while (0)
 #define P_S(b, sg) NSA_PUT_KV((b), sg)
 #define C_S(i, b) do { const int cur_ = __builtin_amdgcn_readfirstlane((int)blist[(i)]); const unsigned s4_ = __builtin_amdgcn_readfirstlane((unsigned)sel4[cur_]); \
-        if (s4_ && !(abl & 1)) nsa_lds_block<false>(lds + (b) * NSA_BUF, 64 * cur_, t, (s4_ >> tl) & 1u, head, qf, relb, btab, ms, ls, os, lane); } while (0)
+        if (s4_ && !(abl & 1)) nsa_lds_block<false>(lds + (b) * NSA_BUF, 64 * cur_, t, t0, (s4_ >> tl) & 1u, head, qf, relb, btab, ms, ls, os, lane); } while (0)
     NSA_PIPELINE(nblk, F_S, P_S, C_S);
 #undef F_S
 #undef P_S
 #undef C_S
-    f32x4 ow[4]; float mw = -INFINITY, lw = 0.f;
+    f32x4 ow[4]; float mw = NSA_MASK, lw = 0.f;
 #pragma unroll
     for (int dt = 0; dt < 4; ++dt) ow[dt] = (f32x4){0.f, 0.f, 0.f, 0.f};
     const int wb0 = (T0 - 511) < 0 ? 0 : (T0 - 511) >> 6, wb1 = (T0 + 31) >> 6;
 #define F_W(i, sg) NSA_FETCH_KV(PA_KW, VTW, 64 * (wb0 + (i)), sg)
 #define P_W(b, sg) NSA_PUT_KV((b), sg)
 #define C_W(i, b) do { const int bi_ = wb0 + (i); if (64 * bi_ + 63 >= t0 - 511 && 64 * bi_ <= t0 + 3 && !(abl & 2)) \
-        nsa_lds_block<true>(lds + (b) * NSA_BUF, 64 * bi_, t, true, head, qf, relb, btab, mw, lw, ow, lane); } while (0)
+        nsa_lds_block<true>(lds + (b) * NSA_BUF, 64 * bi_, t, t0, true, head, qf, relb, btab, mw, lw, ow, lane); } while (0)
     NSA_PIPELINE(wb1 - wb0 + 1, F_W, P_W, C_W);
 #undef F_W
 #undef P_W
@@ -1105,7 +1157,7 @@
         __syncthreads();
         LAS int* btab = (LAS int*)(ldsl + BTAB_OFF);
         if (tid < 128) { int b = tid; if (tid >= 16) { const float v = logf((float)tid / 16.f) / 2.0794415416798357f * 16.f; b = 16 + (int)v; if (b > 31) b = 31; } btab[tid] = b; }
-        if (tid < 256) ((LAS float*)(ldsl + RELB_OFF))[tid] = args.in[I_RELB][tid];
+        if (tid < 256) ((LAS float*)(ldsl + RELB_OFF))[tid] = args.in[I_RELB][tid] * 1.4426950408889634f;
         __syncthreads();
     }
 #if MK_ONE_LAUNCH
@@ -1113,6 +1165,9 @@
 #endif
 #pragma unroll 1
     for (int pc = args.ph_lo; pc < args.ph_hi; ++pc) {
+        const __attribute__((address_space(4))) Args* ap = (const __attribute__((address_space(4))) Args*)__builtin_amdgcn_kernarg_segment_ptr();
+        asm volatile("" : "+s"(ap));
+#define args (*ap)
         const unsigned pe = args.prog[pc];
         const int kind = pe & 15, sub = (pe >> 4) & 1, b = (pe >> 5) & 1, l = (pe >> 6) & 1, pmode = (pe >> 8) & 3; const bool mixer = (pe >> 7) & 1;
         unsigned char* ws = args.ws;
@@ -1268,6 +1323,7 @@
 #if MK_ONE_LAUNCH
         if (pc + 1 < args.ph_hi) xcd_barrier(bar);
 #endif
+#undef args
     }
 }
 
```

Result: faster. 4.719 ms (-11.5%).
